# Optimization experiments

Measured on AMD Instinct MI355X. Metric: run time of the kernel, lower is better.

## Reference

```python
"""Hybrid bidirectional encoder layer with parallel head groups (Hymba-style).

Each layer is a single mixer sub-layer with sandwich RMSNorm:
  h   = RMSNorm_pre(x)
  z   = h @ W_in          (one combined projection, columns split among head groups)
  A   = MLA attention head group (low-rank q / kv compression, decoupled shared rotary key,
        bidirectional softmax over all positions, swept in 128-query blocks)
  B   = S5 head group (32 channel groups of 16 -> 64-dim complex diagonal state each,
        ZOH discretisation, forward + backward associative scans with separate parameters,
        Re(C h) + D u, then GELU + GLU)
  each branch: RMSNorm(branch) * SiLU(gate)   (gates come from the same projection)
  out = concat(A, B) @ W_out ;  x <- x + RMSNorm_post(out)

Inputs: x (BATCH, SEQ, D_MODEL) float32, positions (BATCH, SEQ) int32, per-layer
parameters stacked with leading DEPTH axis. Output: (BATCH, SEQ, D_MODEL).
"""
import math
import jax, jax.numpy as jnp
from jax import lax
import numpy as np

D_MODEL = 1024
BATCH = 32
SEQ = 2048
DEPTH = 1

D_MIX = D_MODEL
ATTN_WIDTH = D_MIX // 2
SSM_WIDTH = D_MIX - ATTN_WIDTH
QK_NOPE_DIM = 128
QK_ROPE_DIM = 64
V_HEAD_DIM = 128
N_ATTN_HEADS = ATTN_WIDTH // V_HEAD_DIM
Q_RANK = D_MODEL // 4
KV_RANK = D_MODEL // 8
ROPE_THETA = 10000.0
Q_BLOCK = 128
SSM_GROUP_CH = 16
SSM_GROUPS = SSM_WIDTH // SSM_GROUP_CH
SSM_STATE = 64
DT_MIN = 1e-3
DT_MAX = 1e-1
EPS = 1e-6
SPLITS = (Q_RANK, KV_RANK, QK_ROPE_DIM, ATTN_WIDTH, SSM_WIDTH, SSM_WIDTH)
D_IN = sum(SPLITS)


def _rms_norm(x, g):
    xf = x.astype(jnp.float32)
    y = xf * lax.rsqrt(jnp.mean(xf * xf, axis=-1, keepdims=True) + EPS)
    return (y * g.astype(jnp.float32)).astype(x.dtype)


def _rope_tables(positions, dim):
    inv_freq = ROPE_THETA ** (-jnp.arange(0, dim, 2, dtype=jnp.float32) / dim)
    ang = positions.astype(jnp.float32)[..., None] * inv_freq
    return jnp.cos(ang), jnp.sin(ang)


def _apply_rope(t, cos, sin):
    tf = t.astype(jnp.float32)
    t1, t2 = jnp.split(tf, 2, axis=-1)
    return jnp.concatenate([t1 * cos - t2 * sin, t1 * sin + t2 * cos], axis=-1).astype(t.dtype)


def _mla_attention(z_q, z_kv, z_kr, positions, q_norm_g, w_uq, kv_norm_g, w_ukv):
    """Bidirectional multi-head latent attention. Returns (B, S, N_ATTN_HEADS*V_HEAD_DIM)."""
    bsz, seq, _ = z_q.shape
    q = (_rms_norm(z_q, q_norm_g) @ w_uq).reshape(bsz, seq, N_ATTN_HEADS, QK_NOPE_DIM + QK_ROPE_DIM)
    q_nope, q_rope = q[..., :QK_NOPE_DIM], q[..., QK_NOPE_DIM:]
    kv = (_rms_norm(z_kv, kv_norm_g) @ w_ukv).reshape(bsz, seq, N_ATTN_HEADS, QK_NOPE_DIM + V_HEAD_DIM)
    k_nope, v = kv[..., :QK_NOPE_DIM], kv[..., QK_NOPE_DIM:]
    cos, sin = _rope_tables(positions, QK_ROPE_DIM)
    q_rope = _apply_rope(q_rope, cos[:, :, None, :], sin[:, :, None, :])
    k_rope = _apply_rope(z_kr, cos, sin)
    n_blocks = seq // Q_BLOCK
    scale = (QK_NOPE_DIM + QK_ROPE_DIM) ** -0.5

    def to_blocks(t):
        return t.reshape(bsz, n_blocks, Q_BLOCK, *t.shape[2:]).swapaxes(0, 1)

    def attend_block(args):
        qn, qr = args
        s = (jnp.einsum('bqhd,bkhd->bhqk', qn, k_nope, preferred_element_type=jnp.float32)
             + jnp.einsum('bqhr,bkr->bhqk', qr, k_rope, preferred_element_type=jnp.float32))
        p = jax.nn.softmax(s * scale, axis=-1).astype(v.dtype)
        return jnp.einsum('bhqk,bkhd->bqhd', p, v)

    o = lax.map(attend_block, (to_blocks(q_nope), to_blocks(q_rope)))
    return o.swapaxes(0, 1).reshape(bsz, seq, N_ATTN_HEADS * V_HEAD_DIM)


def _diag_scan_op(e_i, e_j):
    a_i, b_i = e_i
    a_j, b_j = e_j
    return a_j * a_i, a_j * b_i + b_j


def _s5_bidirectional(u, lam_re, lam_im, log_dt, b_re, b_im, c_re, c_im, d_skip):
    """u: (B, S, SSM_WIDTH). Per-direction params: lam (2,G,P), log_dt (2,G),
    b (2,G,P,H), c (2,G,H,P); d_skip (SSM_WIDTH,). Returns (B, S, SSM_WIDTH)."""
    bsz, seq, _ = u.shape
    u_t = u.astype(jnp.float32).reshape(bsz, seq, SSM_GROUPS, SSM_GROUP_CH).transpose(1, 0, 2, 3)
    u_c = u_t.astype(jnp.complex64)
    y = jnp.zeros_like(u_t)
    for direction, reverse in ((0, False), (1, True)):
        lam = lax.complex(jnp.minimum(lam_re[direction].astype(jnp.float32), -1e-4),
                          lam_im[direction].astype(jnp.float32))
        dt = jnp.exp(log_dt[direction].astype(jnp.float32))[:, None]
        lam_bar = jnp.exp(lam * dt)
        b = lax.complex(b_re[direction].astype(jnp.float32), b_im[direction].astype(jnp.float32))
        b_bar = ((lam_bar - 1.0) / lam)[..., None] * b
        c = lax.complex(c_re[direction].astype(jnp.float32), c_im[direction].astype(jnp.float32))
        bu = jnp.einsum('sbgh,gph->sbgp', u_c, b_bar)
        a = jnp.broadcast_to(lam_bar, (seq, 1, SSM_GROUPS, SSM_STATE))
        _, h = lax.associative_scan(_diag_scan_op, (a, bu), reverse=reverse, axis=0)
        y = y + jnp.real(jnp.einsum('sbgp,ghp->sbgh', h, c))
    y = y + d_skip.astype(jnp.float32).reshape(SSM_GROUPS, SSM_GROUP_CH) * u_t
    return y.transpose(1, 0, 2, 3).reshape(bsz, seq, SSM_WIDTH).astype(u.dtype)


def setup_inputs(seed: int = 0) -> dict:
    key = jax.random.key(seed)
    ks = jax.random.split(key, 24)
    f32 = jnp.float32
    L, G, P, H = DEPTH, SSM_GROUPS, SSM_STATE, SSM_GROUP_CH

    def nrm(k, shape, std):
        return jax.random.normal(k, shape, f32) * std

    def gain(k, n):
        return 1.0 + 0.05 * jax.random.normal(k, (L, n), f32)

    x = jax.random.normal(ks[0], (BATCH, SEQ, D_MODEL), f32)
    inc = jax.random.randint(ks[1], (BATCH, SEQ), 1, 3, dtype=jnp.int32)
    positions = jnp.cumsum(inc, axis=1, dtype=jnp.int32) - 1
    n_idx = jnp.arange(P, dtype=f32)
    lam_re = -0.5 + 0.01 * jax.random.normal(ks[2], (L, 2, G, P), f32)
    lam_im = math.pi * n_idx + 0.01 * jax.random.normal(ks[3], (L, 2, G, P), f32)
    log_dt = jax.random.uniform(ks[4], (L, 2, G), f32, math.log(DT_MIN), math.log(DT_MAX))
    return {
        "x": x,
        "positions": positions,
        "pre_norm_g": gain(ks[5], D_MODEL),
        "w_in": nrm(ks[6], (L, D_MODEL, D_IN), D_MODEL ** -0.5),
        "q_norm_g": gain(ks[7], Q_RANK),
        "w_uq": nrm(ks[8], (L, Q_RANK, N_ATTN_HEADS * (QK_NOPE_DIM + QK_ROPE_DIM)), Q_RANK ** -0.5),
        "kv_norm_g": gain(ks[9], KV_RANK),
        "w_ukv": nrm(ks[10], (L, KV_RANK, N_ATTN_HEADS * (QK_NOPE_DIM + V_HEAD_DIM)), KV_RANK ** -0.5),
        "attn_out_g": gain(ks[11], ATTN_WIDTH),
        "s5_lam_re": lam_re,
        "s5_lam_im": lam_im,
        "s5_log_dt": log_dt,
        "s5_b_re": nrm(ks[12], (L, 2, G, P, H), (2.0 * H) ** -0.5),
        "s5_b_im": nrm(ks[13], (L, 2, G, P, H), (2.0 * H) ** -0.5),
        "s5_c_re": nrm(ks[14], (L, 2, G, H, P), (2.0 * P) ** -0.5),
        "s5_c_im": nrm(ks[15], (L, 2, G, H, P), (2.0 * P) ** -0.5),
        "s5_d": nrm(ks[16], (L, SSM_WIDTH), 1.0),
        "w_glu": nrm(ks[17], (L, SSM_WIDTH, SSM_WIDTH), SSM_WIDTH ** -0.5),
        "b_glu": nrm(ks[18], (L, SSM_WIDTH), 0.02),
        "ssm_out_g": gain(ks[19], SSM_WIDTH),
        "w_out": nrm(ks[20], (L, D_MIX, D_MODEL), D_MIX ** -0.5),
        "post_norm_g": gain(ks[21], D_MODEL),
    }


def reference(x, positions, pre_norm_g, w_in, q_norm_g, w_uq, kv_norm_g, w_ukv, attn_out_g,
              s5_lam_re, s5_lam_im, s5_log_dt, s5_b_re, s5_b_im, s5_c_re, s5_c_im, s5_d,
              w_glu, b_glu, ssm_out_g, w_out, post_norm_g):
    split_points = list(np.cumsum(SPLITS)[:-1])
    for l in range(DEPTH):
        h = _rms_norm(x, pre_norm_g[l])
        z = h @ w_in[l]
        z_q, z_kv, z_kr, g_attn, u_ssm, g_ssm = jnp.split(z, split_points, axis=-1)
        attn = _mla_attention(z_q, z_kv, z_kr, positions, q_norm_g[l], w_uq[l], kv_norm_g[l], w_ukv[l])
        attn = _rms_norm(attn, attn_out_g[l]) * jax.nn.silu(g_attn)
        ssm = _s5_bidirectional(u_ssm, s5_lam_re[l], s5_lam_im[l], s5_log_dt[l], s5_b_re[l], s5_b_im[l],
                                s5_c_re[l], s5_c_im[l], s5_d[l])
        ssm = jax.nn.gelu(ssm)
        ssm = ssm * jax.nn.sigmoid(ssm @ w_glu[l] + b_glu[l])
        ssm = _rms_norm(ssm, ssm_out_g[l]) * jax.nn.silu(g_ssm)
        mixed = jnp.concatenate([attn, ssm], axis=-1) @ w_out[l]
        x = x + _rms_norm(mixed, post_norm_g[l])
    return x
```

## Files before the change

kernel.hip:

```cpp
#include <hip/hip_runtime.h>
#include <hip/hip_cooperative_groups.h>
#include <stdint.h>
#include <cstdio>

typedef unsigned short bf16_t;
typedef short bf16x8 __attribute__((ext_vector_type(8)));
typedef short s16x4 __attribute__((ext_vector_type(4)));
typedef float f32x16 __attribute__((ext_vector_type(16)));
typedef float f32x4 __attribute__((ext_vector_type(4)));
typedef float f32x2 __attribute__((ext_vector_type(2)));
typedef unsigned u32x4 __attribute__((ext_vector_type(4)));
typedef unsigned u32x2 __attribute__((ext_vector_type(2)));

__device__ __forceinline__ float bf2f(bf16_t v) { return __uint_as_float(((unsigned)v) << 16); }
__device__ __forceinline__ bf16_t f2bf(float f) { unsigned u = __float_as_uint(f); u += 0x7fffu + ((u >> 16) & 1u); return (bf16_t)(u >> 16); }
__device__ __forceinline__ unsigned pack2(float lo, float hi) { unsigned r; asm("v_cvt_pk_bf16_f32 %0, %1, %2" : "=v"(r) : "v"(lo), "v"(hi)); return r; }
__device__ __forceinline__ float sigmoid_f(float v) { return __builtin_amdgcn_rcpf(1.f + __builtin_amdgcn_exp2f(-1.4426950408889634f * v)); }
__device__ __forceinline__ float silu_f(float v) { return v * sigmoid_f(v); }
__device__ __forceinline__ float gelu_tanh_f(float v) {
  const float u2 = 1.5957691216057308f * v * fmaf(0.044715f * v, v, 1.f);
  return v * sigmoid_f(u2);
}

__device__ __forceinline__ int opaque(int x) { asm volatile("" : "+v"(x)); return x; }
constexpr int NB = 32, SEQ = 2048, DM = 1024, NTOK = NB * SEQ;
constexpr int QR = 256, KVR = 128, ROPE = 64, AW = 512, SW = 512, DIN = 1984, DINP = 2048;
constexpr int NH = 4, DQK = 192, DV = 128;
constexpr int SG = 32, SH = 16, SP = 64;
constexpr float EPS = 1e-6f;
constexpr int C_ZQ = 0, C_ZKV = 256, C_ZKR = 384, C_GA = 448, C_US = 960, C_GS = 1472;

constexpr size_t al256(size_t x) { return (x + 255) / 256 * 256; }
constexpr size_t WS_WIN = 0;
constexpr size_t WS_WUQ = WS_WIN + (size_t)DINP * DM * 2;
constexpr size_t WS_WUKV = WS_WUQ + (size_t)768 * 256 * 2;
constexpr size_t WS_WGLU = WS_WUKV + (size_t)1024 * 128 * 2;
constexpr size_t WS_WOUT = WS_WGLU + (size_t)512 * 512 * 2;
constexpr size_t WS_S5P = WS_WOUT + (size_t)1024 * 1024 * 2;
constexpr size_t WS_S5MQ = WS_S5P + (size_t)32 * 256 * 256 * 2;
constexpr size_t WS_S5LT = WS_S5MQ + (size_t)32 * 256 * 512 * 2;
constexpr size_t WS_ROPE = al256(WS_S5LT + (size_t)32 * 2 * 64 * 2 * 4);
constexpr size_t WS_RSX = WS_ROPE + (size_t)NTOK * 64 * 4;
constexpr size_t WS_RSQ = WS_RSX + (size_t)NTOK * 4;
constexpr size_t WS_RSKV = WS_RSQ + (size_t)NTOK * 4;
constexpr size_t WS_GAT = WS_RSKV + (size_t)NTOK * 4;
constexpr size_t WS_GSS = WS_GAT + (size_t)NTOK * 512 * 2;
constexpr size_t WS_US = WS_GSS + (size_t)NTOK * 512 * 2;
constexpr size_t WS_Q = WS_US + (size_t)NTOK * 512 * 2;
constexpr size_t WS_K = WS_Q + (size_t)NTOK * NH * DQK * 2;
constexpr size_t WS_V = WS_K + (size_t)NTOK * NH * DQK * 2;
constexpr size_t WS_XB = WS_V + (size_t)NTOK * NH * DV * 2;
constexpr size_t WS_ZQ = WS_XB + (size_t)NTOK * DM * 2;
constexpr size_t WS_ZKV = WS_ZQ + (size_t)NTOK * 256 * 2;
constexpr size_t WS_O = WS_ZKV + (size_t)NTOK * 128 * 2;
constexpr size_t WS_YS = WS_O + (size_t)NTOK * 512 * 2;
constexpr size_t WS_SCR = WS_YS + (size_t)NTOK * 512 * 2;
constexpr size_t WS_BAR = WS_SCR + (size_t)256 * 393216;
constexpr size_t WS_SSA = WS_BAR + 4096;
constexpr size_t WS_END = WS_SSA + (size_t)NTOK * 16;
constexpr size_t WS_AMIX = WS_XB;
constexpr size_t WS_MIXED = WS_Q;
static_assert(WS_END <= (size_t)1024 * 1024 * 1024, "workspace exceeds 1 GiB");
static_assert((size_t)NTOK * 1024 * 4 <= WS_XB - WS_Q, "mixed alias too large");

struct Params {
  const float* x; const int* pos; const float* pre_g; const float* w_in; const float* q_g; const float* w_uq; const float* kv_g; const float* w_ukv;
  const float* ao_g; const float* lam_re; const float* lam_im; const float* log_dt; const float* b_re; const float* b_im; const float* c_re; const float* c_im;
  const float* s5d; const float* w_glu; const float* b_glu; const float* so_g; const float* w_out; const float* post_g;
  float* out; char* ws;
};
__device__ __forceinline__ void transpose_tile(const float* __restrict__ src, int Nsrc, const float* __restrict__ g0, const float* __restrict__ g1, int gsplit,
                                               bf16_t* __restrict__ dst, int K, int n0, int k0, float* tile, bool tiled = false) {
  const int tid = threadIdx.x;
  const int c = tid & 63, r0 = tid >> 6, n = n0 + c;
  float v[8], gg[8];
#pragma unroll
  for (int i = 0; i < 8; ++i) { const int k = k0 + r0 + 8 * i; v[i] = (n < Nsrc) ? src[(size_t)k * Nsrc + n] : 0.f; gg[i] = g0 ? (k < gsplit ? g0[k] : g1[k - gsplit]) : 1.f; }
#pragma unroll
  for (int i = 0; i < 8; ++i) tile[(r0 + 8 * i) * 65 + c] = v[i] * gg[i];
  __syncthreads();
#pragma unroll
  for (int i = 0; i < 8; ++i) { const int rr = r0 + 8 * i, n = n0 + rr, k = k0 + c;
    const size_t di = tiled ? ((size_t)((n >> 8) * (K >> 5) + (k >> 5)) * 8192 + (size_t)(n & 255) * 32 + (k & 31)) : ((size_t)n * K + k);
    dst[di] = f2bf(tile[c * 65 + rr]); }
  __syncthreads();
}

__device__ void prep_xconv(const Params& p, int slot0, int myslots, int nslot);
__device__ void prep_s5_group(const Params& p, int g, int half, char* lds);
__device__ void prep_phase(const Params& p, int bid, int nblk, float* tile) {
  char* ws = p.ws;
  const int tid = threadIdx.x;
  int wb = bid, nwb = nblk;
  const bool split = (nblk >= 128), s5blk = split && bid < 64;
  if (split) { if (s5blk) { prep_s5_group(p, bid >> 1, bid & 1, (char*)tile); return; } wb = bid - 64; nwb = nblk - 64; }
  else { for (int j = bid; j < 64; j += nblk) prep_s5_group(p, j >> 1, j & 1, (char*)tile); }
  const int T_IN = 32 * 16, T_UQ = 12 * 4, T_UKV = 16 * 2, T_GLU = 8 * 8, T_OUT = 16 * 16;
  const int TT = T_IN + T_UQ + T_UKV + T_GLU + T_OUT;
  for (int j = wb; j < TT; j += nwb) {
    int t = j;
    if (t < T_IN) { transpose_tile(p.w_in, DIN, p.pre_g, p.pre_g, 1 << 30, (bf16_t*)(ws + WS_WIN), DM, (t % 32) * 64, (t / 32) * 64, tile, true); continue; }
    t -= T_IN;
    if (t < T_UQ) { transpose_tile(p.w_uq, 768, p.q_g, p.q_g, 1 << 30, (bf16_t*)(ws + WS_WUQ), 256, (t % 12) * 64, (t / 12) * 64, tile); continue; }
    t -= T_UQ;
    if (t < T_UKV) { transpose_tile(p.w_ukv, 1024, p.kv_g, p.kv_g, 1 << 30, (bf16_t*)(ws + WS_WUKV), 128, (t % 16) * 64, (t / 16) * 64, tile); continue; }
    t -= T_UKV;
    if (t < T_GLU) { transpose_tile(p.w_glu, 512, nullptr, nullptr, 0, (bf16_t*)(ws + WS_WGLU), 512, (t % 8) * 64, (t / 8) * 64, tile); continue; }
    t -= T_GLU;
    transpose_tile(p.w_out, 1024, p.ao_g, p.so_g, 512, (bf16_t*)(ws + WS_WOUT), 1024, (t % 16) * 64, (t / 16) * 64, tile);
  }
  {
    float* rope = (float*)(ws + WS_ROPE);
    const int c = tid & 31;
    const float inv = powf(10000.f, -(float)(2 * c) / 64.f);
    const size_t stride = (size_t)nwb * 512;
    for (size_t i0 = (size_t)wb * 512 + tid; i0 < (size_t)NTOK * 32; i0 += 4 * stride) {
      int ps[4];
#pragma unroll
      for (int u = 0; u < 4; ++u) { const size_t i = i0 + u * stride; ps[u] = (i < (size_t)NTOK * 32) ? p.pos[i >> 5] : 0; }
#pragma unroll
      for (int u = 0; u < 4; ++u) { const size_t i = i0 + u * stride;
        if (i < (size_t)NTOK * 32) { const float ang = (float)ps[u] * inv; const double a = (double)ang, k = rint(a * 0.15915494309189535);
          const float r = (float)(a - k * 6.283185307179586); *(f32x2*)(rope + i * 2) = (f32x2){cosf(r), sinf(r)}; } }
    }
  }
  prep_xconv(p, wb, 1, nwb);
}

__device__ void prep_s5_group(const Params& p, int g, int half, char* lds) {
  f32x2* pw = (f32x2*)lds;
  f32x2* bb = (f32x2*)(lds + 17408);
  float* kt = (float*)(lds + 17408 + 16384);
  f32x2* cc = (f32x2*)(lds + 17408 + 16384 + 32768);
  const int tid = threadIdx.x, nt = blockDim.x;
  f32x2* cf = (f32x2*)(lds + 17408 + 16384 + 32768 + 16384);
  for (int i = tid; i < 128; i += nt) {
    const int dir = i >> 6, pp = i & 63;
    const double lr = (double)fminf(p.lam_re[(dir * SG + g) * SP + pp], -1e-4f), li = (double)p.lam_im[(dir * SG + g) * SP + pp];
    const double dt = exp((double)p.log_dt[dir * SG + g]);
    const double zr = lr * dt, zi = li * dt, er = exp(zr), br_ = er * cos(zi), bi_ = er * sin(zi);
    double wr = 1.0, wi = 0.0;
    for (int t = 0; t <= 16; ++t) { pw[i * 17 + t] = (f32x2){(float)wr, (float)wi}; const double nr = wr * br_ - wi * bi_, ni = wr * bi_ + wi * br_; wr = nr; wi = ni; }
    const double ar = br_ - 1.0, ai = bi_, den = lr * lr + li * li;
    cf[i] = (f32x2){(float)((ar * lr + ai * li) / den), (float)((ai * lr - ar * li) / den)};
  }
  __syncthreads();
  for (int i = tid; i < 128 * 16; i += nt) {
    const int dp = i >> 4, h = i & 15, dir = dp >> 6, pp = dp & 63;
    const f32x2 c = cf[dp];
    const float br = p.b_re[((dir * SG + g) * SP + pp) * SH + h], bi = p.b_im[((dir * SG + g) * SP + pp) * SH + h];
    bb[i] = (f32x2){c[0] * br - c[1] * bi, c[0] * bi + c[1] * br};
  }
  for (int i = tid; i < 2048; i += nt) { const int dir = i >> 10, h = (i >> 6) & 15, pp = i & 63;
    cc[i] = (f32x2){p.c_re[((dir * SG + g) * SH + h) * SP + pp], p.c_im[((dir * SG + g) * SH + h) * SP + pp]}; }
  __syncthreads();
  if (half == 0)
  for (int i = tid; i < 512; i += nt) {
    const int dir = i >> 8, tau = (i >> 4) & 15, h = i & 15;
    float s[16];
#pragma unroll
    for (int h2 = 0; h2 < 16; ++h2) s[h2] = 0.f;
    for (int pp = 0; pp < 64; ++pp) {
      const f32x2 c = cc[(dir * 16 + h) * 64 + pp], w = pw[(dir * 64 + pp) * 17 + tau];
      const float er = c[0] * w[0] - c[1] * w[1], ei = c[0] * w[1] + c[1] * w[0];
#pragma unroll
      for (int h2 = 0; h2 < 16; ++h2) { const f32x2 b = bb[(dir * 64 + pp) * 16 + h2]; s[h2] += er * b[0] - ei * b[1]; }
    }
#pragma unroll
    for (int h2 = 0; h2 < 16; ++h2) kt[i * 16 + h2] = s[h2];
  }
  __syncthreads();
  bf16_t* P = (bf16_t*)(p.ws + WS_S5P) + (size_t)g * 65536;
  if (half == 1)
  for (int i = tid; i < 65536; i += nt) {
    const int n = i >> 8, k = i & 255, dir = n >> 7, pp = (n & 127) >> 1, ri = n & 1, s = k >> 4, h2 = k & 15;
    const f32x2 w = pw[(dir * 64 + pp) * 17 + (dir ? s : 15 - s)], b = bb[(dir * 64 + pp) * 16 + h2];
    P[i] = f2bf(ri ? (w[0] * b[1] + w[1] * b[0]) : (w[0] * b[0] - w[1] * b[1]));
  }
  bf16_t* MQ = (bf16_t*)(p.ws + WS_S5MQ) + (size_t)g * 131072;
  for (int i = tid; i < 131072; i += nt) {
    const int n = i >> 9, k = i & 511, ii = n >> 4, h = n & 15;
    if ((k < 256) != (half == 0)) continue;
    float v;
    if (k < 256) { const int s = k >> 4, h2 = k & 15;
      if (ii > s) v = kt[((0 * 16 + (ii - s)) * 16 + h) * 16 + h2];
      else if (ii < s) v = kt[((1 * 16 + (s - ii)) * 16 + h) * 16 + h2];
      else v = kt[((0 * 16 + 0) * 16 + h) * 16 + h2] + kt[((1 * 16 + 0) * 16 + h) * 16 + h2];
    } else { const int kk = k - 256, dir = kk >> 7, pp = (kk & 127) >> 1, ri = kk & 1;
      const f32x2 c = cc[(dir * 16 + h) * 64 + pp], w = pw[(dir * 64 + pp) * 17 + (dir ? 16 - ii : ii + 1)];
      v = ri ? -(c[0] * w[1] + c[1] * w[0]) : (c[0] * w[0] - c[1] * w[1]);
    }
    MQ[i] = f2bf(v);
  }
  f32x2* LT = (f32x2*)(p.ws + WS_S5LT) + g * 128;
  if (half == 1) for (int i = tid; i < 128; i += nt) LT[i] = pw[i * 17 + 16];
  __syncthreads();
}

__device__ void prep_xconv(const Params& p, int slot0, int myslots, int nslot) {
  char* ws = p.ws;
  const int tid = opaque(threadIdx.x);

    bf16_t* xb = (bf16_t*)(ws + WS_XB); float* rsx = (float*)(ws + WS_RSX);
    const int lane = tid & 63, w = tid >> 6;
#pragma unroll 1
    for (int sl = 0; sl < myslots; ++sl)
#pragma unroll 1
    for (int v0 = ((slot0 + sl) * 8 + w) * 4; v0 < NTOK; v0 += nslot * 8 * 4) {
      const int tv = v0 >> 8, itv = tv >> 5, rest = tv & 31, r0 = ((32 * (rest >> 2) + 4 * (7 - itv) + (rest & 3)) << 8) + (v0 & 255);
      f32x4 v[4][4];
#pragma unroll
      for (int u = 0; u < 4; ++u)
#pragma unroll
        for (int i = 0; i < 4; ++i) v[u][i] = __builtin_nontemporal_load((const f32x4*)(p.x + (size_t)(r0 + u) * DM + i * 256 + lane * 4));
#pragma unroll
      for (int u = 0; u < 4; ++u) {
        float s = 0.f;
#pragma unroll
        for (int i = 0; i < 4; ++i) s += v[u][i][0] * v[u][i][0] + v[u][i][1] * v[u][i][1] + v[u][i][2] * v[u][i][2] + v[u][i][3] * v[u][i][3];
#pragma unroll
        for (int o = 32; o > 0; o >>= 1) s += __shfl_xor(s, o);
        if (lane == 0) rsx[r0 + u] = rsqrtf(s * (1.f / DM) + EPS);
#pragma unroll
        for (int i = 0; i < 4; ++i) { const u32x2 o2 = {pack2(v[u][i][0], v[u][i][1]), pack2(v[u][i][2], v[u][i][3])}; const int row = r0 + u, col = i * 256 + lane * 4;
          *(u32x2*)(xb + (size_t)((row >> 8) * 32 + (col >> 5)) * 8192 + (size_t)(row & 255) * 32 + (col & 31)) = o2; }
      }
    }
}

constexpr int GEMM_LDS = 131072;
#define LDS_BARRIER() do { asm volatile("s_waitcnt lgkmcnt(0)" ::: "memory"); __builtin_amdgcn_s_barrier(); } while (0)
__device__ __forceinline__ int lds_off(int row, int chunk) { return row * 128 + ((chunk ^ ((row >> 1) & 7)) << 4); }

struct GemmRegs { u32x4 ra[4], rb[4]; };
struct GNext { const bf16_t* A; int lda; size_t gs, kts; const bf16_t* B; int ldb; size_t ktsB; int krot, nk; };
__device__ __forceinline__ void gemm256(const bf16_t* __restrict__ A1, int lda1, size_t gs1, size_t ktsA1, int nk1, const bf16_t* __restrict__ A2, int lda2, size_t gs2, size_t ktsA2, int nk2,
                                        const bf16_t* __restrict__ Bt, int ldb, size_t ktsB, char* lds, f32x16 (&acc)[2][4], GemmRegs& G, bool pre, int krot = 0, bool keep_acc = false) {
  const int tid = opaque(threadIdx.x), lane = tid & 63, w = tid >> 6, wm = w >> 2, wn = w & 3, l31 = lane & 31, hi = lane >> 5;
  const int srow = tid >> 3, sch = tid & 7, nk = nk1 + nk2;
  if (!keep_acc) {
#pragma unroll
    for (int nt = 0; nt < 2; ++nt)
#pragma unroll
      for (int mt = 0; mt < 4; ++mt)
#pragma unroll
        for (int r = 0; r < 16; ++r) acc[nt][mt][r] = 0.f;
  }
  const int soff = lds_off(srow, sch);
  const int xoff = (128 * wm + l31) * 128, woff = 32768 + (64 * wn + l31) * 128, swz = (l31 >> 1) & 7;
#define GLOAD(kt) do { const int kq = krot ? (((kt) + krot) & (nk - 1)) : (kt); const bf16_t* Ap; int lda; if (kq < nk1) { Ap = A1 + (size_t)kq * ktsA1 + (sch >> 1) * gs1; lda = lda1; } else { Ap = A2 + (size_t)(kq - nk1) * ktsA2 + (sch >> 1) * gs2; lda = lda2; } \
    _Pragma("unroll") for (int i = 0; i < 4; ++i) G.ra[i] = *(const u32x4*)(Ap + (size_t)(srow + 64 * i) * lda + (sch & 1) * 8); \
    _Pragma("unroll") for (int i = 0; i < 4; ++i) G.rb[i] = *(const u32x4*)(Bt + (size_t)(srow + 64 * i) * ldb + (size_t)kq * ktsB + sch * 8); } while (0)
#define SWRITE(st) do { char* base = lds + (st) * 65536 + soff; \
    _Pragma("unroll") for (int i = 0; i < 4; ++i) { *(u32x4*)(base + 8192 * i) = G.ra[i]; *(u32x4*)(base + 32768 + 8192 * i) = G.rb[i]; } } while (0)
  if (!pre) GLOAD(0);
  SWRITE(0); __syncthreads();
#pragma unroll 1
  for (int kt = 0; kt < nk; ++kt) {
    if (kt + 1 < nk) GLOAD(kt + 1);;
    const char* sb = lds + (kt & 1) * 65536;
#pragma unroll
    for (int ks = 0; ks < 4; ++ks) {
      const int co = ((2 * ks + hi) ^ swz) << 4;
      bf16x8 xf[4], wf[2];
#pragma unroll
      for (int mt = 0; mt < 4; ++mt) xf[mt] = *(const bf16x8*)(sb + xoff + mt * 4096 + co);
#pragma unroll
      for (int nt = 0; nt < 2; ++nt) wf[nt] = *(const bf16x8*)(sb + woff + nt * 4096 + co);
#pragma unroll
      for (int nt = 0; nt < 2; ++nt)
#pragma unroll
        for (int mt = 0; mt < 4; ++mt) acc[nt][mt] = __builtin_amdgcn_mfma_f32_32x32x16_bf16(wf[nt], xf[mt], acc[nt][mt], 0, 0, 0);
    }
    if (kt + 1 < nk) SWRITE((kt + 1) & 1);
    __syncthreads();
  }
#undef GLOAD
#undef SWRITE
}

__device__ __forceinline__ void dma16g(const void* gsrc, unsigned lds_dst) {
  unsigned keep;
  asm volatile("s_mov_b32 %0, m0\n\ts_mov_b32 m0, %2\n\ts_nop 0\n\tglobal_load_lds_dwordx4 %1, off\n\ts_mov_b32 m0, %0" : "=&s"(keep) : "v"(gsrc), "s"(lds_dst) : "memory");
}
__device__ __forceinline__ int sw4(int b) { return (0x78 >> (2 * b)) & 3; }
__device__ __forceinline__ void gemm256_dma(const bf16_t* __restrict__ A1, int lda1, size_t gs1, size_t ktsA1, int nk1, const bf16_t* __restrict__ A2, int lda2, size_t gs2, size_t ktsA2, int nk2,
                                        const bf16_t* __restrict__ Bt, int ldb, size_t ktsB, char* lds, f32x4 (&acc)[4][8], int krot = 0, bool keep_acc = false, const float* resc = nullptr, size_t hsA = 32, size_t hsB = 32) {
  const int tid = opaque(threadIdx.x), lane = tid & 63, w = __builtin_amdgcn_readfirstlane(tid >> 6), wm = w >> 2, wn = w & 3, l15 = lane & 15;
  const int nk = nk1 + nk2, ns = 2 * nk;
  if (!keep_acc) {
#pragma unroll
    for (int nt = 0; nt < 4; ++nt)
#pragma unroll
      for (int mt = 0; mt < 8; ++mt) acc[nt][mt] = (f32x4){0.f, 0.f, 0.f, 0.f};
  }
  const int rb0 = 16 * w + (lane >> 2), rb1 = 16 * (w + 8) + (lane >> 2);
  const int c0 = (lane & 3) ^ sw4((rb0 >> 2) & 3), c1 = (lane & 3) ^ sw4((rb1 >> 2) & 3);
  const unsigned ldsb = (unsigned)(uintptr_t)lds;
#define DMA_SETUP(st_) const int st3_ = (st_), t64_ = st3_ >> 1, hf_ = st3_ & 1, kq_ = krot ? (resc ? ((t64_ & (nk >> 1)) | ((t64_ + krot) & ((nk >> 1) - 1))) : ((t64_ + krot) & (nk - 1))) : t64_; \
    const bf16_t* Ap_; int lda_; size_t gs_; if (kq_ < nk1) { Ap_ = A1 + (size_t)kq_ * ktsA1; lda_ = lda1; gs_ = gs1; } else { Ap_ = A2 + (size_t)(kq_ - nk1) * ktsA2; lda_ = lda2; gs_ = gs2; } \
    const unsigned sb3_ = ldsb + (st3_ & 3) * 32768; const bf16_t* Bp_ = Bt + (size_t)kq_ * ktsB + hf_ * hsB;
#define DMA_PIECE(q) do { if (more) { \
    if ((q) == 0) dma16g(Ap_ + (size_t)rb0 * lda_ + (size_t)hf_ * hsA + (size_t)(c0 >> 1) * gs_ + (c0 & 1) * 8, __builtin_amdgcn_readfirstlane(sb3_ + w * 1024)); \
    if ((q) == 1) dma16g(Ap_ + (size_t)rb1 * lda_ + (size_t)hf_ * hsA + (size_t)(c1 >> 1) * gs_ + (c1 & 1) * 8, __builtin_amdgcn_readfirstlane(sb3_ + (w + 8) * 1024)); \
    if ((q) == 2) dma16g(Bp_ + (size_t)rb0 * ldb + c0 * 8, __builtin_amdgcn_readfirstlane(sb3_ + 16384 + w * 1024)); \
    if ((q) == 3) dma16g(Bp_ + (size_t)rb1 * ldb + c1 * 8, __builtin_amdgcn_readfirstlane(sb3_ + 16384 + (w + 8) * 1024)); } } while (0)
  const int co = (((lane >> 4) ^ sw4(l15 >> 2)) << 4), xoff = (128 * wm + l15) * 64 + co, woff = 16384 + (64 * wn + l15) * 64 + co;
  { const bool more = true; { DMA_SETUP(0) DMA_PIECE(0); DMA_PIECE(1); DMA_PIECE(2); DMA_PIECE(3); } { DMA_SETUP(1) DMA_PIECE(0); DMA_PIECE(1); DMA_PIECE(2); DMA_PIECE(3); } { DMA_SETUP(2) DMA_PIECE(0); DMA_PIECE(1); DMA_PIECE(2); DMA_PIECE(3); } }
#define MMA8(NT) do { _Pragma("unroll") for (int mt = 0; mt < 8; ++mt) acc[NT][mt] = __builtin_amdgcn_mfma_f32_16x16x32_bf16(wf[NT], xf[mt], acc[NT][mt], 0, 0, 0); } while (0)
#pragma unroll 1
  for (int st = 0; st < ns; ++st) {
    if (st + 2 < ns) asm volatile("s_waitcnt vmcnt(8)" ::: "memory"); else if (st + 1 < ns) asm volatile("s_waitcnt vmcnt(4)" ::: "memory"); else asm volatile("s_waitcnt vmcnt(0)" ::: "memory");
    __builtin_amdgcn_s_barrier();
    const bool more = st + 3 < ns;
    DMA_SETUP(st + 3)
    if (resc && st == (ns >> 1)) {
#pragma unroll
      for (int nt = 0; nt < 4; ++nt)
#pragma unroll
        for (int mt = 0; mt < 8; ++mt)
#pragma unroll
          for (int r = 0; r < 4; ++r) acc[nt][mt][r] *= resc[mt];
    }
    const char* sb = lds + (st & 3) * 32768;
    bf16x8 xf[8], wf[4];
    wf[0] = *(const bf16x8*)(sb + woff);
#pragma unroll
    for (int mt = 0; mt < 8; ++mt) xf[mt] = *(const bf16x8*)(sb + xoff + mt * 1024);
#pragma unroll
    for (int nt = 1; nt < 4; ++nt) wf[nt] = *(const bf16x8*)(sb + woff + nt * 1024);
    MMA8(0);
    __builtin_amdgcn_sched_barrier(0); DMA_PIECE(0); __builtin_amdgcn_sched_barrier(0);
    MMA8(1);
    __builtin_amdgcn_sched_barrier(0); DMA_PIECE(1); __builtin_amdgcn_sched_barrier(0);
    MMA8(2);
    __builtin_amdgcn_sched_barrier(0); DMA_PIECE(2); __builtin_amdgcn_sched_barrier(0);
    MMA8(3);
    __builtin_amdgcn_sched_barrier(0); DMA_PIECE(3); __builtin_amdgcn_sched_barrier(0);
    asm volatile("s_waitcnt lgkmcnt(0)" ::: "memory");
  }
#undef DMA_SETUP
#undef DMA_PIECE
#undef MMA8
  __syncthreads();
}

__device__ __forceinline__ void gemm_preload(const GNext nxt, GemmRegs& G) {
  if (!nxt.A) return;
  const int tid = opaque(threadIdx.x), srow = tid >> 3, sch = tid & 7;
  const int kq = nxt.krot ? (nxt.krot & (nxt.nk - 1)) : 0;
  const bf16_t* Ap = nxt.A + (size_t)kq * nxt.kts + (sch >> 1) * nxt.gs;
#pragma unroll
  for (int i = 0; i < 4; ++i) G.ra[i] = *(const u32x4*)(Ap + (size_t)(srow + 64 * i) * nxt.lda + (sch & 1) * 8);
#pragma unroll
  for (int i = 0; i < 4; ++i) G.rb[i] = *(const u32x4*)(nxt.B + (size_t)(srow + 64 * i) * nxt.ldb + (size_t)kq * nxt.ktsB + sch * 8);
}

__device__ __forceinline__ void tile_put(char* lds, int row, int col, unsigned w0, unsigned w1) {
  const u32x2 v = {w0, w1};
  *(u32x2*)(lds + row * 512 + ((((col >> 3) ^ row) & 31) << 4) + ((col & 7) << 1)) = v;
}
__device__ __forceinline__ u32x4 tile_get(const char* lds, int row, int chunk) { return *(const u32x4*)(lds + row * 512 + (((chunk ^ row) & 31) << 4)); }
__device__ __forceinline__ void st16(bf16_t* d, u32x4 v, bool nt) {
  if (nt) __builtin_nontemporal_store(v, (u32x4*)d);
  else *(u32x4*)d = v;
}
__device__ __forceinline__ void tile_out(const char* lds, bf16_t* base, size_t ld, int nrep, size_t rstride, bool wt = false) {
  const int tid = threadIdx.x, chunk = tid & 31, r0 = tid >> 5;
#pragma unroll 1
  for (int hb = 0; hb < 2; ++hb) {
    u32x4 v[8];
#pragma unroll
    for (int i = 0; i < 8; ++i) v[i] = tile_get(lds, r0 + 16 * (8 * hb + i), chunk);
#pragma unroll
    for (int i = 0; i < 8; ++i) {
      bf16_t* d = base + (size_t)(r0 + 16 * (8 * hb + i)) * ld;
      st16(d, v[i], wt);
      if (nrep > 1) { st16(d + rstride, v[i], wt); st16(d + 2 * rstride, v[i], wt); st16(d + 3 * rstride, v[i], wt); }
    }
  }
}
#ifndef WT_STORES
#define WT_STORES 0
#endif
constexpr int LX_RSX = GEMM_LDS, LX_SSQ = GEMM_LDS + 1024  , LX_SSKV = GEMM_LDS + 5120  , LX_END = GEMM_LDS + 7168;

__device__ __forceinline__ int crow(int r, int hi) { return (r & 3) + 8 * (r >> 2) + 4 * hi; }

__device__ void phase1_win(const Params& p, int mtile, int ntile, char* lds, int krot) {
  char* ws = p.ws;
  const int tid = threadIdx.x;
  const int m0 = mtile * 256, bat = m0 / SEQ, s0 = m0 % SEQ;
  float* rsx = (float*)(lds + LX_RSX); float* ssq = (float*)(lds + LX_SSQ); float* sskv = (float*)(lds + LX_SSKV);
  bf16_t* xb = (bf16_t*)(ws + WS_XB); bf16_t* zq = (bf16_t*)(ws + WS_ZQ); bf16_t* zkv = (bf16_t*)(ws + WS_ZKV);
  bf16_t* gat = (bf16_t*)(ws + WS_GAT); bf16_t* gss = (bf16_t*)(ws + WS_GSS); bf16_t* us = (bf16_t*)(ws + WS_US);
  bf16_t* Q = (bf16_t*)(ws + WS_Q); bf16_t* Kf = (bf16_t*)(ws + WS_K); bf16_t* V = (bf16_t*)(ws + WS_V);
  const float* rope = (const float*)(ws + WS_ROPE);
  { const int tp = opaque(tid); if (tp < 256) rsx[tp] = ((const float*)(ws + WS_RSX))[m0 + tp]; }
  __syncthreads();
  f32x4 acc[4][8];
  {
    const int n0 = ntile * 256;
    gemm256_dma(xb + (size_t)mtile * 16 * 16384, 32, 16, 16384, 16, xb, 32, 16, 16384, 0, (const bf16_t*)(ws + WS_WIN) + (size_t)ntile * 16 * 16384, 32, 16384, lds, acc, krot, false, nullptr, 8192, 8192);
    {
      const int tid_o = opaque(threadIdx.x), lane_o = tid_o & 63, l15 = lane_o & 15, q4 = lane_o >> 4, w = tid_o >> 6, wm = w >> 2, wn = w & 3;
      const int cb = n0 + 64 * wn;
      if (cb == C_ZKR) {
#pragma unroll
        for (int mt = 0; mt < 8; ++mt) {
          const int rl = 128 * wm + 16 * mt + l15;
          const float rs = rsx[rl];
          const float* rp = rope + ((size_t)(m0 + rl) * 32 + 4 * q4) * 2;
#pragma unroll
          for (int nt = 0; nt < 2; ++nt) {
            const f32x4 t0 = *(const f32x4*)(rp + 32 * nt), t1 = *(const f32x4*)(rp + 32 * nt + 4);
            const float cs[4] = {t0[0], t0[2], t1[0], t1[2]}, sn[4] = {t0[1], t0[3], t1[1], t1[3]};
            float o1[4], o2[4];
#pragma unroll
            for (int e = 0; e < 4; ++e) { const float a = acc[nt][mt][e] * rs, bb = acc[nt + 2][mt][e] * rs; o1[e] = a * cs[e] - bb * sn[e]; o2[e] = a * sn[e] + bb * cs[e]; }
            tile_put(lds, rl, 64 * wn + 16 * nt + 4 * q4, pack2(o1[0], o1[1]), pack2(o1[2], o1[3]));
            tile_put(lds, rl, 64 * wn + 32 + 16 * nt + 4 * q4, pack2(o2[0], o2[1]), pack2(o2[2], o2[3]));
          }
          if (mt & 1) __builtin_amdgcn_sched_barrier(0);
        }
      } else if (cb < C_ZKR) {
#pragma unroll
        for (int mt = 0; mt < 8; ++mt) {
          const int rl = 128 * wm + 16 * mt + l15;
          const float rs = rsx[rl];
          float sq = 0.f;
#pragma unroll
          for (int nt = 0; nt < 4; ++nt) {
            float v[4];
#pragma unroll
            for (int e = 0; e < 4; ++e) { v[e] = acc[nt][mt][e] * rs; sq += v[e] * v[e]; }
            tile_put(lds, rl, 64 * wn + 16 * nt + 4 * q4, pack2(v[0], v[1]), pack2(v[2], v[3]));
          }
          sq += __shfl_xor(sq, 16); sq += __shfl_xor(sq, 32);
          if (q4 == 0) { if (cb < C_ZKV) ssq[wn * 256 + rl] = sq; else sskv[wn * 256 + rl] = sq; }
          if (mt & 1) __builtin_amdgcn_sched_barrier(0);
        }
      } else if (cb < DIN) {
        const bool gate = !(cb >= C_US && cb < C_GS);
#pragma unroll
        for (int mt = 0; mt < 8; ++mt) {
          const int rl = 128 * wm + 16 * mt + l15;
          const float rs = rsx[rl];
#pragma unroll
          for (int nt = 0; nt < 4; ++nt) {
            float v[4];
#pragma unroll
            for (int e = 0; e < 4; ++e) { v[e] = acc[nt][mt][e] * rs; if (gate) v[e] = silu_f(v[e]); }
            tile_put(lds, rl, 64 * wn + 16 * nt + 4 * q4, pack2(v[0], v[1]), pack2(v[2], v[3]));
          }
          if (mt & 1) __builtin_amdgcn_sched_barrier(0);
        }
      }
    }
    __syncthreads();
    {
      const int col = n0 + (opaque(tid) & 31) * 8;
      bf16_t* base = nullptr; size_t ld = 0; int nrep = 1;
      if (col < C_ZKV) { base = zq + (size_t)m0 * 256 + col; ld = 256; }
      else if (col < C_ZKR) { base = zkv + (size_t)m0 * 128 + (col - C_ZKV); ld = 128; }
      else if (col < C_GA) { base = Kf + (((size_t)bat * NH) * SEQ + s0) * DQK + 128 + (col - C_ZKR); ld = DQK; nrep = 4; }
      else if (col < C_US) { base = gat + (size_t)m0 * 512 + (col - C_GA); ld = 512; }
      else if (col < C_GS) { const int cc = col - C_US; base = us + ((size_t)(cc >> 4) * NTOK + m0) * 16 + (cc & 15); ld = 16; }
      else if (col < DIN) { base = gss + (size_t)m0 * 512 + (col - C_GS); ld = 512; }
      if (base) tile_out(lds, base, ld, nrep, (size_t)SEQ * DQK, (col >= C_GA && col < C_US) || col >= C_GS);
    }
    __syncthreads();
  }
}

__device__ void phase1_up(const Params& p, int mtile, int which, char* lds, bool partials) {
  GemmRegs G;
  char* ws = p.ws;
  const int tid = threadIdx.x, lane = tid & 63, w = tid >> 6, wm = w >> 2, wn = w & 3;
  const int m0 = mtile * 256, bat = m0 / SEQ, s0 = m0 % SEQ;
  float* ssqp = (float*)(lds + LX_SSQ); float* sskp = (float*)(lds + LX_SSKV); float* ssq = (float*)(lds + LX_END); float* sskv = (float*)(lds + LX_END + 1024);
  bf16_t* zq = (bf16_t*)(ws + WS_ZQ); bf16_t* zkv = (bf16_t*)(ws + WS_ZKV);
  bf16_t* Q = (bf16_t*)(ws + WS_Q); bf16_t* Kf = (bf16_t*)(ws + WS_K); bf16_t* V = (bf16_t*)(ws + WS_V);
  const float* rope = (const float*)(ws + WS_ROPE);
  if (partials) { const int tp = opaque(tid); if (tp < 256) { ssq[tp] = ssqp[tp] + ssqp[256 + tp] + ssqp[512 + tp] + ssqp[768 + tp]; sskv[tp] = sskp[tp] + sskp[256 + tp]; } }
  else {
    const int lane_s = opaque(lane);
#pragma unroll 1
    for (int rr = 0; rr < 32; rr += 8) {
      u32x2 a[8]; unsigned b[8];
#pragma unroll
      for (int u = 0; u < 8; ++u) { const size_t row = m0 + w * 32 + rr + u; a[u] = *(const u32x2*)(zq + row * 256 + lane_s * 4); b[u] = *(const unsigned*)(zkv + row * 128 + lane_s * 2); }
#pragma unroll
      for (int u = 0; u < 8; ++u) {
        const float q0 = __uint_as_float(a[u][0] << 16), q1 = __uint_as_float(a[u][0] & 0xffff0000u), q2 = __uint_as_float(a[u][1] << 16), q3 = __uint_as_float(a[u][1] & 0xffff0000u);
        const float k0 = __uint_as_float(b[u] << 16), k1 = __uint_as_float(b[u] & 0xffff0000u);
        float sq = q0 * q0 + q1 * q1 + q2 * q2 + q3 * q3, sk = k0 * k0 + k1 * k1;
#pragma unroll
        for (int o = 32; o > 0; o >>= 1) { sq += __shfl_xor(sq, o); sk += __shfl_xor(sk, o); }
        if (lane == 0) { ssq[w * 32 + rr + u] = sq; sskv[w * 32 + rr + u] = sk; }
      }
    }
  }
  __syncthreads();
  f32x16 acc[2][4];
  if (which & 1) {
#pragma unroll 1
    for (int ntile = 0; ntile < 3; ++ntile) {
      const int n0 = ntile * 256;
      const bf16_t* wuq = (const bf16_t*)(ws + WS_WUQ);
      const GNext nx = (ntile < 2) ? GNext{zq + (size_t)m0 * 256, 256, 16, 64, wuq + (size_t)(n0 + 256) * 256, 256, 64, 0, 4}
                     : ((which & 2) ? GNext{zkv + (size_t)m0 * 128, 128, 16, 64, (const bf16_t*)(ws + WS_WUKV), 128, 64, 0, 2} : GNext{nullptr, 0, 0, 0, nullptr, 0, 0, 0, 0});
      gemm256(zq + (size_t)m0 * 256, 256, 16, 64, 4, zq, 256, 16, 64, 0, wuq + (size_t)n0 * 256, 256, 64, lds, acc, G, ntile > 0);
      {
        const int lane_o = opaque(lane), l31 = lane_o & 31, hi = lane_o >> 5;
        const int cb = n0 + 64 * wn, d0 = cb % DQK;
#pragma unroll
        for (int mt = 0; mt < 4; ++mt) {
          const int rl = 128 * wm + 32 * mt + l31;
          const float rs = rsqrtf(ssq[rl] * (1.f / 256.f) + EPS);
          if (d0 == 128) {
            const float* rp = rope + ((size_t)(m0 + rl) * 32 + 4 * hi) * 2;
#pragma unroll
            for (int q = 0; q < 4; ++q) {
              const f32x4 t0 = *(const f32x4*)(rp + 16 * q), t1 = *(const f32x4*)(rp + 16 * q + 4);
              const float cs[4] = {t0[0], t0[2], t1[0], t1[2]}, sn[4] = {t0[1], t0[3], t1[1], t1[3]};
              float o1[4], o2[4];
#pragma unroll
              for (int e = 0; e < 4; ++e) { const float a = acc[0][mt][4 * q + e] * rs, bb = acc[1][mt][4 * q + e] * rs; o1[e] = a * cs[e] - bb * sn[e]; o2[e] = a * sn[e] + bb * cs[e]; }
              tile_put(lds, rl, 64 * wn + 8 * q + 4 * hi, pack2(o1[0], o1[1]), pack2(o1[2], o1[3]));
              tile_put(lds, rl, 64 * wn + 32 + 8 * q + 4 * hi, pack2(o2[0], o2[1]), pack2(o2[2], o2[3]));
            }
          } else {
#pragma unroll
            for (int nt = 0; nt < 2; ++nt)
#pragma unroll
              for (int q = 0; q < 4; ++q)
                tile_put(lds, rl, 64 * wn + 32 * nt + 8 * q + 4 * hi, pack2(acc[nt][mt][4 * q] * rs, acc[nt][mt][4 * q + 1] * rs), pack2(acc[nt][mt][4 * q + 2] * rs, acc[nt][mt][4 * q + 3] * rs));
          }
          __builtin_amdgcn_sched_barrier(0);
        }
      }
      gemm_preload(nx, G);
      __syncthreads();
      { const int col = n0 + (opaque(tid) & 31) * 8, h = col / DQK, d = col % DQK;
        tile_out(lds, Q + (((size_t)bat * NH + h) * SEQ + s0) * DQK + d, DQK, 1, 0, false); }
      __syncthreads();
    }
  }
  if (which & 2) {
#pragma unroll 1
    for (int ntile = 0; ntile < 4; ++ntile) {
      const int n0 = ntile * 256;
      const bf16_t* wukv = (const bf16_t*)(ws + WS_WUKV);
      const GNext nx = (ntile < 3) ? GNext{zkv + (size_t)m0 * 128, 128, 16, 64, wukv + (size_t)(n0 + 256) * 128, 128, 64, 0, 2} : GNext{nullptr, 0, 0, 0, nullptr, 0, 0, 0, 0};
      gemm256(zkv + (size_t)m0 * 128, 128, 16, 64, 2, zkv, 128, 16, 64, 0, wukv + (size_t)n0 * 128, 128, 64, lds, acc, G, ntile > 0 || (which & 1));
      {
        const int lane_o = opaque(lane), l31 = lane_o & 31, hi = lane_o >> 5;
#pragma unroll
        for (int mt = 0; mt < 4; ++mt) {
          const int rl = 128 * wm + 32 * mt + l31;
          const float rs = rsqrtf(sskv[rl] * (1.f / 128.f) + EPS);
#pragma unroll
          for (int nt = 0; nt < 2; ++nt)
#pragma unroll
            for (int q = 0; q < 4; ++q)
              tile_put(lds, rl, 64 * wn + 32 * nt + 8 * q + 4 * hi, pack2(acc[nt][mt][4 * q] * rs, acc[nt][mt][4 * q + 1] * rs), pack2(acc[nt][mt][4 * q + 2] * rs, acc[nt][mt][4 * q + 3] * rs));
          __builtin_amdgcn_sched_barrier(0);
        }
      }
      gemm_preload(nx, G);
      __syncthreads();
      { const int col = n0 + (opaque(tid) & 31) * 8, h = col >> 8, d = col & 255;
        bf16_t* base = (d < 128) ? Kf + (((size_t)bat * NH + h) * SEQ + s0) * DQK + d : V + (((size_t)bat * NH + h) * SEQ + s0) * DV + (d - 128);
        tile_out(lds, base, (d < 128) ? DQK : DV, 1, 0, false); }
      __syncthreads();
    }
  }
  __syncthreads();
}
#ifndef P3_ROT
#define P3_ROT 1
#endif
constexpr int L3_SSA = GEMM_LDS  , L3_SSS = GEMM_LDS + 1024  , L3_SSM = GEMM_LDS + 5120  ;

__device__ void phase3_tile(const Params& p, int mtile, char* lds) {
  GemmRegs G;
  char* ws = p.ws;
  const int tid = threadIdx.x, lane = tid & 63, w = tid >> 6, wm = w >> 2, wn = w & 3;
  const int m0 = mtile * 256;
  float* ssa = (float*)(lds + L3_SSA); float* sss = (float*)(lds + L3_SSS); float* ssm = (float*)(lds + L3_SSM);
  const bf16_t* ys = (const bf16_t*)(ws + WS_YS);
  const bf16_t* gat = (const bf16_t*)(ws + WS_GAT); const bf16_t* gss = (const bf16_t*)(ws + WS_GSS);
  bf16_t* amix = (bf16_t*)(ws + WS_AMIX); bf16_t* mixed = (bf16_t*)(ws + WS_MIXED);
  f32x16 acc[2][4];
  f32x4 acc4[4][8];
#pragma unroll 1
  for (int ntile = 0; ntile < 2; ++ntile) {
    const int n0 = ntile * 256;
    const bf16_t* wglu = (const bf16_t*)(ws + WS_WGLU); const bf16_t* wout = (const bf16_t*)(ws + WS_WOUT);
    const int rot3 = P3_ROT ? ((blockIdx.x >> 3) & 7) : 0;
    const GNext nxg = (ntile == 0) ? GNext{ys + (size_t)m0 * 16, 16, (size_t)NTOK * 16, 4 * ((size_t)NTOK * 16), wglu + (size_t)256 * 512, 512, 64, rot3, 8}
                                   : GNext{nullptr, 0, 0, 0, nullptr, 0, 0, 0, 0};
    gemm256(ys + (size_t)m0 * 16, 16, (size_t)NTOK * 16, 4 * ((size_t)NTOK * 16), 8, ys, 16, 16, 64, 0, wglu + (size_t)n0 * 512, 512, 64, lds, acc, G, ntile > 0, rot3);
    {
      const int lane_o = opaque(lane), l31 = lane_o & 31, hi = lane_o >> 5;
      const int cb = n0 + 64 * wn;
#pragma unroll
      for (int mt = 0; mt < 4; ++mt) {
        const int rl = 128 * wm + 32 * mt + l31, row = m0 + rl;
        float sq = 0.f;
#pragma unroll
        for (int nt = 0; nt < 2; ++nt)
#pragma unroll
          for (int q = 0; q < 4; ++q) {
            const int col = cb + 32 * nt + 8 * q + 4 * hi;
            const f32x4 bg = *(const f32x4*)(p.b_glu + col);
            const u32x2 yv = *(const u32x2*)(ys + ((size_t)(col >> 4) * NTOK + row) * 16 + (col & 15));
            const float y[4] = {__uint_as_float(yv[0] << 16), __uint_as_float(yv[0] & 0xffff0000u), __uint_as_float(yv[1] << 16), __uint_as_float(yv[1] & 0xffff0000u)};
            float v[4];
            const u32x2 gv = *(const u32x2*)(gss + (size_t)row * 512 + col);
            const float gg[4] = {__uint_as_float(gv[0] << 16), __uint_as_float(gv[0] & 0xffff0000u), __uint_as_float(gv[1] << 16), __uint_as_float(gv[1] & 0xffff0000u)};
#pragma unroll
            for (int e = 0; e < 4; ++e) { v[e] = y[e] * sigmoid_f(acc[nt][mt][4 * q + e] + bg[e]); sq += v[e] * v[e]; v[e] *= gg[e]; }
            tile_put(lds, rl, 64 * wn + 32 * nt + 8 * q + 4 * hi, pack2(v[0], v[1]), pack2(v[2], v[3]));
          }
        sq += __shfl_xor(sq, 32);
        if (hi == 0) { if (ntile == 0) sss[wn * 256 + rl] = sq; else sss[wn * 256 + rl] += sq; }
        __builtin_amdgcn_sched_barrier(0);
      }
    }
    gemm_preload(nxg, G);
    __syncthreads();
    tile_out(lds, amix + (size_t)m0 * 1024 + 512 + n0 + (opaque(tid) & 31) * 8, 1024, 1, 0);
    __syncthreads();
  }
  __syncthreads();
#pragma unroll 1
  for (int ntile = 0; ntile < 4; ++ntile) {
    const int n0 = ntile * 256;
    float resc[8];
    {
      const int lane_r = opaque(lane), l15r = lane_r & 15;
#pragma unroll
      for (int mt = 0; mt < 8; ++mt) {
        const int rl = 128 * wm + 16 * mt + l15r;
        const f32x4 sa = *(const f32x4*)((const float*)(ws + WS_SSA) + (size_t)(m0 + rl) * 4);
        const float ra = rsqrtf((sa[0] + sa[1] + sa[2] + sa[3]) * (1.f / 512.f) + EPS);
        resc[mt] = ra / rsqrtf((sss[rl] + sss[256 + rl] + sss[512 + rl] + sss[768 + rl]) * (1.f / 512.f) + EPS);
      }
    }
    const bf16_t* wout = (const bf16_t*)(ws + WS_WOUT);
    const int rot3 = P3_ROT ? ((blockIdx.x >> 3) & 7) : 0;
    gemm256_dma(amix + (size_t)m0 * 1024, 1024, 16, 64, 16, amix, 1024, 16, 64, 0, wout + (size_t)n0 * 1024, 1024, 64, lds, acc4, rot3, false, resc);
    {
      const int lane_o = opaque(lane), l15 = lane_o & 15, q4 = lane_o >> 4;
#pragma unroll
      for (int mt = 0; mt < 8; ++mt) {
        const int rl = 128 * wm + 16 * mt + l15;
        const float rsv = rsqrtf((sss[rl] + sss[256 + rl] + sss[512 + rl] + sss[768 + rl]) * (1.f / 512.f) + EPS);
        float sq = 0.f;
#pragma unroll
        for (int nt = 0; nt < 4; ++nt) {
          float v[4];
#pragma unroll
          for (int e = 0; e < 4; ++e) { v[e] = acc4[nt][mt][e] * rsv; sq += v[e] * v[e]; }
          tile_put(lds, rl, 64 * wn + 16 * nt + 4 * q4, pack2(v[0], v[1]), pack2(v[2], v[3]));
        }
        sq += __shfl_xor(sq, 16); sq += __shfl_xor(sq, 32);
        if (q4 == 0) { if (ntile == 0) ssm[wn * 256 + rl] = sq; else ssm[wn * 256 + rl] += sq; }
        if (mt & 1) __builtin_amdgcn_sched_barrier(0);
      }
    }
    __syncthreads();
    tile_out(lds, mixed + (size_t)m0 * 1024 + n0 + (opaque(tid) & 31) * 8, 1024, 1, 0);
    __syncthreads();
  }
  {
    const int tid_o = opaque(tid), c8 = (tid_o & 127) * 8;
    const f32x4 g0 = *(const f32x4*)(p.post_g + c8), g1 = *(const f32x4*)(p.post_g + c8 + 4);
#pragma unroll 1
    for (int r0 = tid_o >> 7; r0 < 256; r0 += 16) {
      bf16x8 mv[4]; f32x4 xa[4], xc[4];
#pragma unroll
      for (int u2 = 0; u2 < 4; ++u2) { const size_t row = m0 + r0 + 4 * u2; mv[u2] = *(const bf16x8*)(mixed + row * 1024 + c8); xa[u2] = __builtin_nontemporal_load((const f32x4*)(p.x + row * DM + c8)); xc[u2] = __builtin_nontemporal_load((const f32x4*)(p.x + row * DM + c8 + 4)); }
#pragma unroll
      for (int u2 = 0; u2 < 4; ++u2) {
        const int rl = r0 + 4 * u2;
        const float rs = rsqrtf((ssm[rl] + ssm[256 + rl] + ssm[512 + rl] + ssm[768 + rl]) * (1.f / DM) + EPS);
        f32x4 oa, oc;
#pragma unroll
        for (int e = 0; e < 4; ++e) { oa[e] = xa[u2][e] + bf2f((bf16_t)mv[u2][e]) * rs * g0[e]; oc[e] = xc[u2][e] + bf2f((bf16_t)mv[u2][4 + e]) * rs * g1[e]; }
        __builtin_nontemporal_store(oa, (f32x4*)(p.out + (size_t)(m0 + rl) * DM + c8)); __builtin_nontemporal_store(oc, (f32x4*)(p.out + (size_t)(m0 + rl) * DM + c8 + 4));
      }
    }
  }
  __syncthreads();
}
#ifndef ATT_LATE
#define ATT_LATE 1
#endif
#ifndef ATT_ROT
#define ATT_ROT 0
#endif
namespace att {
constexpr int NW = 8, QBLK = 32, KVBLK = 64;
constexpr float SCALE = 0.07216878364870322f;
constexpr float THR = 8.f;
constexpr int SHM_V = KVBLK * DV * 2, SHM_K = KVBLK * DQK * 2, LDS_ATTN = 2 * SHM_V + 2 * SHM_K + NW * 64 * 4;
#define SBAR() __builtin_amdgcn_sched_barrier(0)
__device__ __forceinline__ unsigned cvtpk(float lo, float hi) { unsigned r; asm volatile("v_cvt_pk_bf16_f32 %0, %1, %2" : "=v"(r) : "v"(lo), "v"(hi)); return r; }
__device__ __forceinline__ void dma16(const void* gsrc, unsigned lds_dst) {
  unsigned keep;
  asm volatile("s_mov_b32 %0, m0\n\ts_mov_b32 m0, %2\n\ts_nop 0\n\tglobal_load_lds_dwordx4 %1, off\n\ts_mov_b32 m0, %0" : "=&s"(keep) : "v"(gsrc), "s"(lds_dst) : "memory");
}
__device__ __forceinline__ int koff(int row, int c) { return row * 384 + ((c ^ ((row >> 1) & 7)) << 4); }

__device__ __forceinline__ void partialSM(f32x16& p0, f32x16& p1, float& m_reg, float& mn, float& alpha) {
  constexpr float C = SCALE * 1.4426950408889634f;
  float pmax = p0[0];
#pragma unroll
  for (int r = 1; r < 16; ++r) pmax = fmaxf(pmax, p0[r]);
#pragma unroll
  for (int r = 0; r < 16; ++r) pmax = fmaxf(pmax, p1[r]);
  { auto rr = __builtin_amdgcn_permlane32_swap(__float_as_uint(pmax), __float_as_uint(pmax), false, false);
    pmax = fmaxf(__uint_as_float(rr[0]), __uint_as_float(rr[1])); }
  if (__builtin_expect(__all(pmax - m_reg <= THR / SCALE), 1)) { mn = m_reg; alpha = 1.f; }
  else { mn = fmaxf(m_reg, pmax); alpha = __builtin_amdgcn_exp2f((m_reg - mn) * C); m_reg = mn; }
  const float mnC = -mn * C;
#pragma unroll
  for (int r = 0; r < 16; ++r) p0[r] = fmaf(p0[r], C, mnC);
#pragma unroll
  for (int r = 0; r < 16; ++r) p1[r] = fmaf(p1[r], C, mnC);
#pragma unroll
  for (int r = 0; r < 16; ++r) p0[r] = __builtin_amdgcn_exp2f(p0[r]);
}
__device__ __forceinline__ void finishSM(f32x16& p0, f32x16& p1, float alpha, float& l_reg, bf16x8& pa0, bf16x8& pa1, bf16x8& pa2, bf16x8& pa3) {
#pragma unroll
  for (int r = 0; r < 16; ++r) p1[r] = __builtin_amdgcn_exp2f(p1[r]);
  float ps = 0;
#pragma unroll
  for (int r = 0; r < 16; ++r) ps += p0[r];
#pragma unroll
  for (int r = 0; r < 16; ++r) ps += p1[r];
  { auto rr = __builtin_amdgcn_permlane32_swap(__float_as_uint(ps), __float_as_uint(ps), false, false);
    ps = __uint_as_float(rr[0]) + __uint_as_float(rr[1]); }
  l_reg = l_reg * alpha + ps;
#define PK4(P, BASE, OUT) do { unsigned a0 = cvtpk(P[BASE + 0], P[BASE + 1]), a1 = cvtpk(P[BASE + 2], P[BASE + 3]);   \
    unsigned b0 = cvtpk(P[BASE + 4], P[BASE + 5]), b1 = cvtpk(P[BASE + 6], P[BASE + 7]);                              \
    auto r0 = __builtin_amdgcn_permlane32_swap(a0, b0, false, false); auto r1 = __builtin_amdgcn_permlane32_swap(a1, b1, false, false); \
    u32x4 w = {r0[0], r1[0], r0[1], r1[1]}; OUT = *reinterpret_cast<bf16x8*>(&w); } while (0)
  PK4(p0, 0, pa0); PK4(p0, 8, pa1); PK4(p1, 0, pa2); PK4(p1, 8, pa3);
#undef PK4
}
__device__ __forceinline__ void qkt(f32x16& p0, f32x16& p1, const char* Ks, const bf16x8* qr, int r32, int hi) {
#pragma unroll
  for (int r = 0; r < 16; ++r) { p0[r] = 0.f; p1[r] = 0.f; }
  const int sw = (r32 >> 1) & 7; const char* k0p = Ks + r32 * 384; const char* k1p = k0p + 32 * 384;
#pragma unroll
  for (int d0 = 0; d0 < 12; ++d0) { const int off = ((2 * d0 + hi) ^ sw) << 4;
    const bf16x8 b0 = *reinterpret_cast<const bf16x8*>(k0p + off);
    const bf16x8 b1 = *reinterpret_cast<const bf16x8*>(k1p + off);
    p0 = __builtin_amdgcn_mfma_f32_32x32x16_bf16(b0, qr[d0], p0, 0, 0, 0);
    p1 = __builtin_amdgcn_mfma_f32_32x32x16_bf16(b1, qr[d0], p1, 0, 0, 0);
    if ((d0 & 3) == 3) SBAR(); }
}
__device__ __forceinline__ int v_st(int k, int c) { const int kk = (k & ~0xC) | ((k & 4) << 1) | ((k & 8) >> 1); return ((kk >> 3) * 4 + (c >> 5)) * 512 + ((kk & 7) * 32 + (c & 31)) * 2; }
__device__ __forceinline__ int v_rd_base(int lane) { return ((lane & 3) << 3) | (((lane >> 2) & 3) << 6) | (((lane >> 4) & 1) << 5) | (((lane >> 5) & 1) << 8); }
constexpr int v_rd_off(int d0, int ks, int half) { return d0 * 512 + ks * 4096 + half * 2048; }
template <int OFF> __device__ __forceinline__ s16x4 tr_read(int vb) {
  s16x4 r; asm volatile("ds_read_b64_tr_b16 %0, %1 offset:%2" : "=&v"(r) : "v"(vb), "i"(OFF) : "memory"); return r;
}
template <int D0> __device__ __forceinline__ void pv_one(f32x16& od, int vb, bf16x8 pa0, bf16x8 pa1, bf16x8 pa2, bf16x8 pa3) {
  const s16x4 l0 = tr_read<v_rd_off(D0, 0, 0)>(vb), h0 = tr_read<v_rd_off(D0, 0, 1)>(vb), l1 = tr_read<v_rd_off(D0, 1, 0)>(vb), h1 = tr_read<v_rd_off(D0, 1, 1)>(vb);
  const s16x4 l2 = tr_read<v_rd_off(D0, 2, 0)>(vb), h2 = tr_read<v_rd_off(D0, 2, 1)>(vb), l3 = tr_read<v_rd_off(D0, 3, 0)>(vb), h3 = tr_read<v_rd_off(D0, 3, 1)>(vb);
  asm volatile("s_waitcnt lgkmcnt(0)" ::: "memory"); SBAR();
#define PK(L, H) (bf16x8){L[0], L[1], L[2], L[3], H[0], H[1], H[2], H[3]}
  od = __builtin_amdgcn_mfma_f32_32x32x16_bf16(pa0, PK(l0, h0), od, 0, 0, 0);
  od = __builtin_amdgcn_mfma_f32_32x32x16_bf16(pa1, PK(l1, h1), od, 0, 0, 0);
  od = __builtin_amdgcn_mfma_f32_32x32x16_bf16(pa2, PK(l2, h2), od, 0, 0, 0);
  od = __builtin_amdgcn_mfma_f32_32x32x16_bf16(pa3, PK(l3, h3), od, 0, 0, 0);
#undef PK
}
__device__ __forceinline__ void pv_d0(f32x16* o, int vb, bf16x8 pa0, bf16x8 pa1, bf16x8 pa2, bf16x8 pa3) {
  pv_one<0>(o[0], vb, pa0, pa1, pa2, pa3); pv_one<1>(o[1], vb, pa0, pa1, pa2, pa3); pv_one<2>(o[2], vb, pa0, pa1, pa2, pa3); pv_one<3>(o[3], vb, pa0, pa1, pa2, pa3);
}

__device__ __forceinline__ void unit(const bf16_t* __restrict__ Qb, const bf16_t* __restrict__ Kh, const bf16_t* __restrict__ Vh, bf16_t* __restrict__ Ob, const bf16_t* __restrict__ Gb, float* __restrict__ Sb, char* lds, int j0 = 0) {
  const int tid = threadIdx.x, wid = __builtin_amdgcn_readfirstlane(tid >> 6), lane = tid & 63, r32 = lane & 31, hi = lane >> 5;
  char* V_lds = lds; char* K_lds = lds + 2 * SHM_V;
  float* wsf = (float*)(lds + 2 * SHM_V + 2 * SHM_K) + wid * 64; float* li_l = wsf; float* al_l = wsf + 32;
  float m_reg = -1e30f, l_reg = 0; f32x16 o[4]; bf16x8 qr[12];
#pragma unroll
  for (int d = 0; d < 4; ++d)
#pragma unroll
    for (int r = 0; r < 16; ++r) o[d][r] = 0.f;
  const bf16_t* Qw = Qb + (size_t)(wid * QBLK + r32) * DQK + hi * 8;
#pragma unroll
  for (int d0 = 0; d0 < 12; ++d0) qr[d0] = *reinterpret_cast<const bf16x8*>(Qw + d0 * 16);
#pragma unroll
  for (int d0 = 0; d0 < 12; ++d0) asm volatile("" : "+v"(qr[d0]));
  unsigned ksrc[3], vsrc[2];
#pragma unroll
  for (int i = 0; i < 3; ++i) { const int s = (i * 8 + wid) * 64 + lane, row = s / 24, cp = s - row * 24, c = (cp & ~7) | ((cp & 7) ^ ((row >> 1) & 7)); ksrc[i] = row * DQK + c * 8; }
#pragma unroll
  for (int i = 0; i < 2; ++i) { const int s = (i * 8 + wid) * 64 + lane, sub = s >> 5, within = s & 31, kk = (sub >> 2) * 8 + (within >> 2);
    const int k = (kk & ~0xC) | ((kk & 4) << 1) | ((kk & 8) >> 1), c = (sub & 3) * 32 + (within & 3) * 8; vsrc[i] = k * DV + c; }
  const unsigned ldsb = (unsigned)(uintptr_t)lds;
  const int vb0 = (int)(uintptr_t)V_lds + v_rd_base(lane);
#define KDMA(b, k0) do { const int k0_ = (k0), b_ = (b); _Pragma("unroll") for (int q_ = 0; q_ < 3; ++q_) dma16(Kh + (size_t)k0_ * DQK + ksrc[q_], __builtin_amdgcn_readfirstlane(ldsb + 2 * SHM_V + b_ * SHM_K + (q_ * 8 + wid) * 1024)); } while (0)
#define VDMA(b, k0) do { const int k0_ = (k0), b_ = (b); _Pragma("unroll") for (int q_ = 0; q_ < 2; ++q_) dma16(Vh + (size_t)k0_ * DV + vsrc[q_], __builtin_amdgcn_readfirstlane(ldsb + b_ * SHM_V + (q_ * 8 + wid) * 1024)); } while (0)
#define VMWAIT(n) asm volatile("s_waitcnt vmcnt(" #n ")" ::: "memory")
#define RESC(a) do { if (__any((a) < 1.f)) { if (hi == 0) al_l[r32] = (a); asm volatile("s_waitcnt lgkmcnt(0)" ::: "memory"); \
    _Pragma("unroll") for (int d = 0; d < 4; ++d) _Pragma("unroll") for (int r = 0; r < 16; ++r) o[d][r] *= al_l[crow(r, hi)]; } } while (0)
  f32x16 p0, p1; float mn, al; bf16x8 pa0, pa1, pa2, pa3; constexpr int NT = SEQ / KVBLK;
  const bool late = (ATT_LATE) && wid >= 4;
#define XPH(b) do { SBAR(); __builtin_amdgcn_s_setprio(1); qkt(p0, p1, K_lds + (b) * SHM_K, qr, r32, hi); __builtin_amdgcn_s_setprio(0); partialSM(p0, p1, m_reg, mn, al); SBAR(); } while (0)
#define YPH(b) do { SBAR(); RESC(al); finishSM(p0, p1, al, l_reg, pa0, pa1, pa2, pa3); SBAR(); __builtin_amdgcn_s_setprio(1); pv_d0(o, vb0 + (b) * SHM_V, pa0, pa1, pa2, pa3); __builtin_amdgcn_s_setprio(0); SBAR(); } while (0)
#define TILE(t) ((((t) + j0) & (NT - 1)) * KVBLK)
  KDMA(0, TILE(0)); VDMA(0, TILE(0)); VMWAIT(0); __syncthreads();
  if (late) { KDMA(1, TILE(1)); VMWAIT(3); __syncthreads(); }
#pragma unroll 1
  for (int i = 0; i < NT; ++i) {
    const int buf = i & 1;
    if (!late) { if (i + 1 < NT) { KDMA(buf ^ 1, TILE(i + 1)); } } else { if (i + 1 < NT) { VDMA(buf ^ 1, TILE(i + 1)); } }
    XPH(buf);
    if (i + 1 < NT) { if (!late) VMWAIT(3); else VMWAIT(2); } else VMWAIT(0);
    __syncthreads();
    if (!late) { if (i + 1 < NT) { VDMA(buf ^ 1, TILE(i + 1)); } } else { if (i + 2 < NT) { KDMA(buf, TILE(i + 2)); } }
    YPH(buf);
    if (!late) { if (i + 1 < NT) VMWAIT(2); else VMWAIT(0); } else { if (i + 2 < NT) VMWAIT(3); else VMWAIT(0); }
    __syncthreads();
  }
  if (!late) __syncthreads();
#undef XPH
#undef YPH
#undef TILE
  if (hi == 0) li_l[r32] = l_reg; asm volatile("s_waitcnt lgkmcnt(0)" ::: "memory");
  float rli[16];
#pragma unroll
  for (int r = 0; r < 16; ++r) rli[r] = __builtin_amdgcn_rcpf(li_l[crow(r, hi)]);
  char* ow = lds + wid * 8192;
  {
    const int r32e = opaque(r32);
    const bool odd = r32e & 1;
#pragma unroll
    for (int r = 0; r < 16; r += 2) {
      const int orow = crow(r, hi) + (odd ? 1 : 0);
#pragma unroll
      for (int d0 = 0; d0 < 4; ++d0) {
        const float a = o[d0][r] * rli[r], b = o[d0][r + 1] * rli[r + 1];
        const float x = __shfl_xor(odd ? a : b, 1);
        const unsigned w = odd ? pack2(x, b) : pack2(a, x);
        const int col = d0 * 32 + (r32e & ~1);
        *(unsigned*)(ow + orow * 256 + ((((col >> 3) ^ orow) & 15) << 4) + ((col & 7) << 1)) = w;
      }
    }
  }
  asm volatile("s_waitcnt lgkmcnt(0)" ::: "memory");
  {
    const int le = opaque(lane), chunk = le & 15, rsub = le >> 4;
    bf16_t* Ow = Ob + (size_t)(wid * QBLK) * 1024 + chunk * 8; const bf16_t* Gw = Gb + (size_t)(wid * QBLK) * AW + chunk * 8; float* Sw = Sb + (size_t)(wid * QBLK) * 4;
    u32x4 gv[8];
#pragma unroll
    for (int i = 0; i < 8; ++i) gv[i] = *(const u32x4*)(Gw + (size_t)(4 * i + rsub) * AW);
#pragma unroll
    for (int i = 0; i < 8; ++i) {
      const int row = 4 * i + rsub;
      const u32x4 ov = *(const u32x4*)(ow + row * 256 + (((chunk ^ row) & 15) << 4));
      float s = 0.f; u32x4 wv;
#pragma unroll
      for (int e = 0; e < 4; ++e) {
        const float o0 = __uint_as_float(ov[e] << 16), o1 = __uint_as_float(ov[e] & 0xffff0000u);
        s += o0 * o0 + o1 * o1;
        wv[e] = pack2(o0 * __uint_as_float(gv[i][e] << 16), o1 * __uint_as_float(gv[i][e] & 0xffff0000u));
      }
      *(u32x4*)(Ow + (size_t)row * 1024) = wv;
      s += __shfl_xor(s, 1); s += __shfl_xor(s, 2); s += __shfl_xor(s, 4); s += __shfl_xor(s, 8);
      if (chunk == 0) Sw[row * 4] = s;
    }
  }
  __syncthreads();
#undef KDMA
#undef VDMA
#undef VMWAIT
#undef RESC
}
}

__device__ __forceinline__ void attn_unit(const Params& p, int u, char* lds) {
  const int qb = u & 7, bh = u >> 3;
  const bf16_t* Q = (const bf16_t*)(p.ws + WS_Q); const bf16_t* Kf = (const bf16_t*)(p.ws + WS_K); const bf16_t* V = (const bf16_t*)(p.ws + WS_V); bf16_t* amix = (bf16_t*)(p.ws + WS_AMIX); const bf16_t* gat = (const bf16_t*)(p.ws + WS_GAT); float* ssa = (float*)(p.ws + WS_SSA);
  const int b = bh >> 2, h = bh & 3;
  att::unit(Q + ((size_t)bh * SEQ + qb * 256) * DQK, Kf + (size_t)bh * SEQ * DQK, V + (size_t)bh * SEQ * DV, amix + ((size_t)b * SEQ + qb * 256) * 1024 + h * DV, gat + ((size_t)b * SEQ + qb * 256) * AW + h * DV, ssa + ((size_t)b * SEQ + qb * 256) * 4 + h, lds, ATT_ROT * qb);
}
__device__ void s5_unit(const Params& p, int unit, char* lds, char* scr) {
  GemmRegs G;
  const int g = unit & 31, j = unit >> 5;
  const int tid = threadIdx.x, lane = tid & 63, w = tid >> 6, wm = w >> 2, wn = w & 3;
  const bf16_t* U = (const bf16_t*)(p.ws + WS_US) + ((size_t)g * NTOK + (size_t)j * 4096) * 16;
  bf16_t* carry = (bf16_t*)scr;
  f32x16 acc[2][4];
  const bf16_t* mq = (const bf16_t*)(p.ws + WS_S5MQ) + (size_t)g * 131072;
  gemm256(U, 256, 16, 64, 4, U, 256, 16, 64, 0, (const bf16_t*)(p.ws + WS_S5P) + (size_t)g * 65536, 256, 64, lds, acc, G, false);
  {
    const int lane_o = opaque(lane), l31 = lane_o & 31, hi = lane_o >> 5;
#pragma unroll
    for (int mt = 0; mt < 4; ++mt) {
      const int r = 128 * wm + 32 * mt + l31;
#pragma unroll
      for (int nt = 0; nt < 2; ++nt)
#pragma unroll
        for (int q = 0; q < 4; ++q)
          tile_put(lds, r, 64 * wn + 32 * nt + 8 * q + 4 * hi, pack2(acc[nt][mt][4 * q], acc[nt][mt][4 * q + 1]), pack2(acc[nt][mt][4 * q + 2], acc[nt][mt][4 * q + 3]));
      __builtin_amdgcn_sched_barrier(0);
    }
  }
  gemm_preload(GNext{U, 256, 16, 64, mq, 512, 64, 0, 8}, G);
  __syncthreads();
  if (tid < 256) {
    const int bb = tid >> 7, idx = tid & 127, dir = idx >> 6, n = 2 * idx;
    const f32x2 lt = ((const f32x2*)(p.ws + WS_S5LT))[g * 128 + idx];
    float hr = 0.f, hi_ = 0.f;
#pragma unroll 8
    for (int cc = 0; cc < 128; ++cc) {
      const int c = dir ? 127 - cc : cc, r = bb * 128 + c;
      const unsigned sv = *(const unsigned*)(lds + r * 512 + ((((n >> 3) ^ r) & 31) << 4) + ((n & 7) << 1));
      *(unsigned*)(carry + (size_t)r * 256 + n) = pack2(hr, hi_);
      const float sr = __uint_as_float(sv << 16), si = __uint_as_float(sv & 0xffff0000u);
      const float nr = lt[0] * hr - lt[1] * hi_ + sr, ni = lt[0] * hi_ + lt[1] * hr + si;
      hr = nr; hi_ = ni;
    }
  }
  __syncthreads();
  gemm256(U, 256, 16, 64, 4, carry, 256, 16, 64, 4, mq, 512, 64, lds, acc, G, true);
  {
    const int lane_o = opaque(lane), l31 = lane_o & 31, hi = lane_o >> 5;
#pragma unroll
    for (int mt = 0; mt < 4; ++mt) {
      const int r = 128 * wm + 32 * mt + l31;
#pragma unroll
      for (int nt = 0; nt < 2; ++nt)
#pragma unroll
        for (int q = 0; q < 4; ++q) {
          const int n = 64 * wn + 32 * nt + 8 * q + 4 * hi;
          const u32x2 uv = *(const u32x2*)(U + (size_t)r * 256 + n);
          const f32x4 dv = *(const f32x4*)(p.s5d + g * 16 + (n & 15));
          const float u[4] = {__uint_as_float(uv[0] << 16), __uint_as_float(uv[0] & 0xffff0000u), __uint_as_float(uv[1] << 16), __uint_as_float(uv[1] & 0xffff0000u)};
          float y[4];
#pragma unroll
          for (int e = 0; e < 4; ++e) y[e] = gelu_tanh_f(acc[nt][mt][4 * q + e] + dv[e] * u[e]);
          tile_put(lds, r, n, pack2(y[0], y[1]), pack2(y[2], y[3]));
        }
      __builtin_amdgcn_sched_barrier(0);
    }
  }
  __syncthreads();
  tile_out(lds, (bf16_t*)(p.ws + WS_YS) + ((size_t)g * NTOK + (size_t)j * 4096) * 16 + (opaque(tid) & 31) * 8, 256, 1, 0);
  __syncthreads();
}
namespace cg = cooperative_groups;
#ifndef REP_P0
#define REP_P0 1
#endif
#ifndef REP_P1
#define REP_P1 1
#endif
#ifndef REP_P1B
#define REP_P1B 1
#endif
#ifndef REP_S5
#define REP_S5 1
#endif
#ifndef REP_AT
#define REP_AT 1
#endif
#ifndef REP_P3
#define REP_P3 1
#endif

constexpr int LDS_BYTES = GEMM_LDS + 16384;

__global__ __launch_bounds__(512, 1) void hymba_megakernel(Params p) {
  extern __shared__ __attribute__((aligned(16))) char lds[];
  cg::grid_group grid = cg::this_grid();
  const int nblk = gridDim.x, bid = blockIdx.x;
  for (int rep = 0; rep < REP_P0; ++rep) { prep_phase(p, bid, nblk, (float*)lds); }
  grid.sync();
  for (int rep = 0; rep < REP_P1; ++rep) {
    const bool g256 = (nblk == 256);
    const int x = bid & 7, c = bid >> 3, mrow = c >> 3, nc0 = c & 7;
    const int iters = g256 ? 8 : 8 * ((NTOK / 256 - bid + nblk - 1) / nblk);
#pragma unroll 1
    for (int it = 0; it < iters; ++it) {
      const int nt = g256 ? ((nc0 + it) & 7) : (it & 7), mt_ = g256 ? 32 * x + 4 * it + mrow : bid + (it >> 3) * nblk;
      const int up = g256 ? (nt < 2 ? nt + 1 : 0) : (nt == 7 ? 3 : 0);
      phase1_win(p, mt_, nt, lds, 0);
      if (up) phase1_up(p, mt_, up, lds, g256);
    }
  }
  grid.sync();
  {
    const int x = bid & 7, c = bid >> 3;
    char* scr = p.ws + WS_SCR + (size_t)bid * 393216;
    const bool g256 = (nblk == 256);
    const int n5 = g256 ? 2 : (512 - bid + nblk - 1) / nblk, na = g256 ? 4 : (NB * NH * 8 - bid + nblk - 1) / nblk;
    const bool s5first = ((bid >> 6) & 1) == 0;
    if (s5first) {
    for (int rep = 0; rep < REP_S5; ++rep)
#pragma unroll 1
      for (int r = 0; r < n5; ++r) s5_unit(p, g256 ? (4 * x + (c & 3)) + 32 * ((c >> 2) + 8 * r) : bid + r * nblk, lds, scr);
    }
    for (int rep = 0; rep < REP_AT; ++rep)
#pragma unroll 1
      for (int r = 0; r < na; ++r) attn_unit(p, g256 ? ((((4 * x + (3 - r)) * 4 + (c >> 3))) << 3) + (c & 7) : bid + r * nblk, lds);
    if (!s5first) {
    for (int rep = 0; rep < REP_S5; ++rep)
#pragma unroll 1
      for (int r = 0; r < n5; ++r) s5_unit(p, g256 ? (4 * x + (c & 3)) + 32 * ((c >> 2) + 8 * r) : bid + r * nblk, lds, scr);
    }
  }
  grid.sync();
  for (int rep = 0; rep < REP_P3; ++rep) for (int t = bid; t < NTOK / 256; t += nblk) phase3_tile(p, (nblk == 256) ? 32 * (bid & 7) + (bid >> 3) : t, lds);
}

static Params make_params(void* const* d_in, void* d_out, void* d_ws) {
  Params p{};
  p.x = (const float*)d_in[0]; p.pos = (const int*)d_in[1]; p.pre_g = (const float*)d_in[2]; p.w_in = (const float*)d_in[3]; p.q_g = (const float*)d_in[4];
  p.w_uq = (const float*)d_in[5]; p.kv_g = (const float*)d_in[6]; p.w_ukv = (const float*)d_in[7]; p.ao_g = (const float*)d_in[8]; p.lam_re = (const float*)d_in[9];
  p.lam_im = (const float*)d_in[10]; p.log_dt = (const float*)d_in[11]; p.b_re = (const float*)d_in[12]; p.b_im = (const float*)d_in[13]; p.c_re = (const float*)d_in[14];
  p.c_im = (const float*)d_in[15]; p.s5d = (const float*)d_in[16]; p.w_glu = (const float*)d_in[17]; p.b_glu = (const float*)d_in[18]; p.so_g = (const float*)d_in[19];
  p.w_out = (const float*)d_in[20]; p.post_g = (const float*)d_in[21]; p.out = (float*)d_out; p.ws = (char*)d_ws;
  return p;
}

extern "C" void kernel_launch(void* const* d_in, const int* in_sizes, int n_in, void* d_out, int out_size, void* d_ws, size_t ws_size, hipStream_t stream) {
  if (n_in != 22 || in_sizes[0] != NTOK * DM || out_size != NTOK * DM || ws_size < WS_END) {
    fprintf(stderr, "kernel_launch: shape mismatch n_in %d in0 %d out %d ws %zu (need %zu)\n", n_in, n_in > 0 ? in_sizes[0] : -1, out_size, ws_size, (size_t)WS_END);
    return;
  }
  static int grid_blocks = 0;
  if (!grid_blocks) {
    if (hipFuncSetAttribute((const void*)hymba_megakernel, hipFuncAttributeMaxDynamicSharedMemorySize, LDS_BYTES) != hipSuccess) { fprintf(stderr, "kernel_launch: LDS attribute failed\n"); return; }
    int dev = 0, cus = 0, per_cu = 0;
    (void)hipGetDevice(&dev);
    (void)hipDeviceGetAttribute(&cus, hipDeviceAttributeMultiprocessorCount, dev);
    (void)hipOccupancyMaxActiveBlocksPerMultiprocessor(&per_cu, hymba_megakernel, 512, LDS_BYTES);
    if (per_cu < 1 || cus < 1) { fprintf(stderr, "kernel_launch: occupancy query gave %d blocks/CU on %d CUs\n", per_cu, cus); return; }
    grid_blocks = cus;
  }
  Params p = make_params(d_in, d_out, d_ws);
  void* args[] = {&p};
  hipError_t e = hipLaunchCooperativeKernel((void*)hymba_megakernel, dim3(grid_blocks), dim3(512), args, LDS_BYTES, stream);
  if (e != hipSuccess) fprintf(stderr, "cooperative launch failed: %s (grid %d)\n", hipGetErrorString(e), grid_blocks);
}
```

Measured before the change: 1.403 ms.

## Use per-XCD group barriers, 32x32 MFMA GEMM, XCD-local data placement and tiled aliasing

Replaces two of the grid-wide syncs with per-XCD counter barriers in the 256-block configuration, and remaps work so each XCD's phases touch only its own tokens. The main GEMM moves from 16x16x32 to 32x32x16 MFMA with a new swizzle. Workspace is re-aliased into per-tile slices, and the x-conversion writes wider 16-byte stores via lane shuffles. Attention reorders the QK and DMA issue and changes the priority and barrier cadence. These target grid-sync cost, LDS read traffic and cache locality, at the risk of subtle aliasing or barrier races.

New measurement: 1.323 ms. -5.7%, faster.

```diff
diff --git a/kernel.hip b/kernel.hip
--- a/kernel.hip
+++ b/kernel.hip
@@ -39,8 +39,7 @@
 constexpr size_t WS_S5P = WS_WOUT + (size_t)1024 * 1024 * 2;
 constexpr size_t WS_S5MQ = WS_S5P + (size_t)32 * 256 * 256 * 2;
 constexpr size_t WS_S5LT = WS_S5MQ + (size_t)32 * 256 * 512 * 2;
-constexpr size_t WS_ROPE = al256(WS_S5LT + (size_t)32 * 2 * 64 * 2 * 4);
-constexpr size_t WS_RSX = WS_ROPE + (size_t)NTOK * 64 * 4;
+constexpr size_t WS_RSX = al256(WS_S5LT + (size_t)32 * 2 * 64 * 2 * 4);
 constexpr size_t WS_RSQ = WS_RSX + (size_t)NTOK * 4;
 constexpr size_t WS_RSKV = WS_RSQ + (size_t)NTOK * 4;
 constexpr size_t WS_GAT = WS_RSKV + (size_t)NTOK * 4;
@@ -50,7 +49,8 @@
 constexpr size_t WS_K = WS_Q + (size_t)NTOK * NH * DQK * 2;
 constexpr size_t WS_V = WS_K + (size_t)NTOK * NH * DQK * 2;
 constexpr size_t WS_XB = WS_V + (size_t)NTOK * NH * DV * 2;
-constexpr size_t WS_ZQ = WS_XB + (size_t)NTOK * DM * 2;
+constexpr size_t WS_ROPE = WS_XB + (size_t)NTOK * DM * 2;
+constexpr size_t WS_ZQ = WS_ROPE + (size_t)NTOK * 64 * 4;
 constexpr size_t WS_ZKV = WS_ZQ + (size_t)NTOK * 256 * 2;
 constexpr size_t WS_O = WS_ZKV + (size_t)NTOK * 128 * 2;
 constexpr size_t WS_YS = WS_O + (size_t)NTOK * 512 * 2;
@@ -58,10 +58,23 @@
 constexpr size_t WS_BAR = WS_SCR + (size_t)256 * 393216;
 constexpr size_t WS_SSA = WS_BAR + 4096;
 constexpr size_t WS_END = WS_SSA + (size_t)NTOK * 16;
-constexpr size_t WS_AMIX = WS_XB;
+constexpr size_t WS_AMIX = WS_ROPE;
 constexpr size_t WS_MIXED = WS_Q;
 static_assert(WS_END <= (size_t)1024 * 1024 * 1024, "workspace exceeds 1 GiB");
 static_assert((size_t)NTOK * 1024 * 4 <= WS_XB - WS_Q, "mixed alias too large");
+static_assert((size_t)NTOK * 1024 * 2 <= WS_YS - WS_ROPE, "amix alias too large");
+
+__device__ __forceinline__ bf16_t* amix_tile(char* ws, int t) {
+  const int x = t >> 5, k = t & 31;
+  const size_t off = k < 4 ? WS_ROPE + (size_t)x * 2097152 + (size_t)k * 524288 : k < 12 ? WS_ZQ + (size_t)x * 4194304 + (size_t)(k - 4) * 524288
+                   : k < 16 ? WS_ZKV + (size_t)x * 2097152 + (size_t)(k - 12) * 524288 : WS_O + (size_t)x * 8388608 + (size_t)(k - 16) * 524288;
+  return (bf16_t*)(ws + off);
+}
+__device__ __forceinline__ bf16_t* mixed_tile(char* ws, int t) {
+  const int b = t >> 3, k = t & 7;
+  return (bf16_t*)(ws + (k < 6 ? WS_Q + (size_t)b * 3145728 + (size_t)k * 524288 : WS_K + (size_t)b * 3145728 + (size_t)(k - 6) * 524288));
+}
+static_assert((size_t)NTOK / 8 * 64 * 4 == 2097152 && (size_t)NTOK / 8 * 256 * 2 == 4194304 && (size_t)NTOK / 8 * 512 * 2 == 8388608 && (size_t)NH * SEQ * DQK * 2 == 3145728, "tile alias slices");
 
 struct Params {
   const float* x; const int* pos; const float* pre_g; const float* w_in; const float* q_g; const float* w_uq; const float* kv_g; const float* w_ukv;
@@ -69,6 +82,7 @@
   const float* s5d; const float* w_glu; const float* b_glu; const float* so_g; const float* w_out; const float* post_g;
   float* out; char* ws;
 };
+
 __device__ __forceinline__ void transpose_tile(const float* __restrict__ src, int Nsrc, const float* __restrict__ g0, const float* __restrict__ g1, int gsplit,
                                                bf16_t* __restrict__ dst, int K, int n0, int k0, float* tile, bool tiled = false) {
   const int tid = threadIdx.x;
@@ -86,7 +100,7 @@
   __syncthreads();
 }
 
-__device__ void prep_xconv(const Params& p, int slot0, int myslots, int nslot);
+__device__ void prep_xconv(const Params& p, int slot0, int myslots, int nslot, int xcd);
 __device__ void prep_s5_group(const Params& p, int g, int half, char* lds);
 __device__ void prep_phase(const Params& p, int bid, int nblk, float* tile) {
   char* ws = p.ws;
@@ -124,7 +138,8 @@
           const float r = (float)(a - k * 6.283185307179586); *(f32x2*)(rope + i * 2) = (f32x2){cosf(r), sinf(r)}; } }
     }
   }
-  prep_xconv(p, wb, 1, nwb);
+  if (nblk == 256) prep_xconv(p, (bid >> 3) - 8, 1, 24, bid & 7);
+  else prep_xconv(p, wb, 1, nwb, -1);
 }
 
 __device__ void prep_s5_group(const Params& p, int g, int half, char* lds) {
@@ -197,7 +212,7 @@
   __syncthreads();
 }
 
-__device__ void prep_xconv(const Params& p, int slot0, int myslots, int nslot) {
+__device__ void prep_xconv(const Params& p, int slot0, int myslots, int nslot, int xcd) {
   char* ws = p.ws;
   const int tid = opaque(threadIdx.x);
 
@@ -206,8 +221,9 @@
 #pragma unroll 1
     for (int sl = 0; sl < myslots; ++sl)
 #pragma unroll 1
-    for (int v0 = ((slot0 + sl) * 8 + w) * 4; v0 < NTOK; v0 += nslot * 8 * 4) {
-      const int tv = v0 >> 8, itv = tv >> 5, rest = tv & 31, r0 = ((32 * (rest >> 2) + 4 * (7 - itv) + (rest & 3)) << 8) + (v0 & 255);
+    for (int v0 = ((slot0 + sl) * 8 + w) * 4; v0 < (xcd >= 0 ? NTOK / 8 : NTOK); v0 += nslot * 8 * 4) {
+      const int tv = v0 >> 8, itv = tv >> 5, rest = tv & 31;
+      const int r0 = xcd >= 0 ? ((32 * xcd + 4 * (7 - (tv >> 2)) + (tv & 3)) << 8) + (v0 & 255) : ((32 * (rest >> 2) + 4 * (7 - itv) + (rest & 3)) << 8) + (v0 & 255);
       f32x4 v[4][4];
 #pragma unroll
       for (int u = 0; u < 4; ++u)
@@ -221,9 +237,18 @@
 #pragma unroll
         for (int o = 32; o > 0; o >>= 1) s += __shfl_xor(s, o);
         if (lane == 0) rsx[r0 + u] = rsqrtf(s * (1.f / DM) + EPS);
-#pragma unroll
-        for (int i = 0; i < 4; ++i) { const u32x2 o2 = {pack2(v[u][i][0], v[u][i][1]), pack2(v[u][i][2], v[u][i][3])}; const int row = r0 + u, col = i * 256 + lane * 4;
-          *(u32x2*)(xb + (size_t)((row >> 8) * 32 + (col >> 5)) * 8192 + (size_t)(row & 255) * 32 + (col & 31)) = o2; }
+      }
+#pragma unroll
+      for (int u = 0; u < 4; u += 2) {
+        const bool odd = lane & 1;
+#pragma unroll
+        for (int i = 0; i < 4; ++i) {
+          const unsigned a0 = pack2(v[u][i][0], v[u][i][1]), a1 = pack2(v[u][i][2], v[u][i][3]), b0 = pack2(v[u + 1][i][0], v[u + 1][i][1]), b1 = pack2(v[u + 1][i][2], v[u + 1][i][3]);
+          const unsigned r0x = __shfl_xor(odd ? a0 : b0, 1), r1x = __shfl_xor(odd ? a1 : b1, 1);
+          const u32x4 o4 = odd ? (u32x4){r0x, r1x, b0, b1} : (u32x4){a0, a1, r0x, r1x};
+          const int row = r0 + u + (odd ? 1 : 0), col = i * 256 + (lane & ~1) * 4;
+          *(u32x4*)(xb + (size_t)((row >> 8) * 32 + (col >> 5)) * 8192 + (size_t)(row & 255) * 32 + (col & 31)) = o4;
+        }
       }
     }
 }
@@ -283,20 +308,31 @@
   unsigned keep;
   asm volatile("s_mov_b32 %0, m0\n\ts_mov_b32 m0, %2\n\ts_nop 0\n\tglobal_load_lds_dwordx4 %1, off\n\ts_mov_b32 m0, %0" : "=&s"(keep) : "v"(gsrc), "s"(lds_dst) : "memory");
 }
-__device__ __forceinline__ int sw4(int b) { return (0x78 >> (2 * b)) & 3; }
 __device__ __forceinline__ void gemm256_dma(const bf16_t* __restrict__ A1, int lda1, size_t gs1, size_t ktsA1, int nk1, const bf16_t* __restrict__ A2, int lda2, size_t gs2, size_t ktsA2, int nk2,
-                                        const bf16_t* __restrict__ Bt, int ldb, size_t ktsB, char* lds, f32x4 (&acc)[4][8], int krot = 0, bool keep_acc = false, const float* resc = nullptr, size_t hsA = 32, size_t hsB = 32) {
-  const int tid = opaque(threadIdx.x), lane = tid & 63, w = __builtin_amdgcn_readfirstlane(tid >> 6), wm = w >> 2, wn = w & 3, l15 = lane & 15;
+                                        const bf16_t* __restrict__ Bt, int ldb, size_t ktsB, char* lds, f32x16 (&acc)[2][4], int krot = 0, bool keep_acc = false, const float* resc = nullptr, size_t hsA = 32, size_t hsB = 32) {
+  const int tid = opaque(threadIdx.x), lane = tid & 63, w = __builtin_amdgcn_readfirstlane(tid >> 6), wm = w >> 2, wn = w & 3, l31 = lane & 31, hi = lane >> 5;
   const int nk = nk1 + nk2, ns = 2 * nk;
   if (!keep_acc) {
 #pragma unroll
-    for (int nt = 0; nt < 4; ++nt)
-#pragma unroll
-      for (int mt = 0; mt < 8; ++mt) acc[nt][mt] = (f32x4){0.f, 0.f, 0.f, 0.f};
+    for (int nt = 0; nt < 2; ++nt)
+#pragma unroll
+      for (int mt = 0; mt < 4; ++mt)
+#pragma unroll
+        for (int r = 0; r < 16; ++r) acc[nt][mt][r] = 0.f;
   }
   const int rb0 = 16 * w + (lane >> 2), rb1 = 16 * (w + 8) + (lane >> 2);
-  const int c0 = (lane & 3) ^ sw4((rb0 >> 2) & 3), c1 = (lane & 3) ^ sw4((rb1 >> 2) & 3);
+  const int c0 = (lane & 3) ^ ((rb0 >> 2) & 3), c1 = (lane & 3) ^ ((rb1 >> 2) & 3);
   const unsigned ldsb = (unsigned)(uintptr_t)lds;
+#define DMA_STEP(st_) do { const int st__ = (st_), t64 = st__ >> 1, hf = st__ & 1, kq = krot ? (resc ? ((t64 & (nk >> 1)) | ((t64 + krot) & ((nk >> 1) - 1))) : ((t64 + krot) & (nk - 1))) : t64; \
+    const bf16_t* Ap; int lda; size_t gs; if (kq < nk1) { Ap = A1 + (size_t)kq * ktsA1; lda = lda1; gs = gs1; } else { Ap = A2 + (size_t)(kq - nk1) * ktsA2; lda = lda2; gs = gs2; } \
+    const unsigned sb_ = ldsb + (st__ & 3) * 32768; \
+    dma16g(Ap + (size_t)rb0 * lda + (size_t)hf * hsA + (size_t)(c0 >> 1) * gs + (c0 & 1) * 8, __builtin_amdgcn_readfirstlane(sb_ + w * 1024)); \
+    dma16g(Ap + (size_t)rb1 * lda + (size_t)hf * hsA + (size_t)(c1 >> 1) * gs + (c1 & 1) * 8, __builtin_amdgcn_readfirstlane(sb_ + (w + 8) * 1024)); \
+    const bf16_t* Bp = Bt + (size_t)kq * ktsB + hf * hsB; \
+    dma16g(Bp + (size_t)rb0 * ldb + c0 * 8, __builtin_amdgcn_readfirstlane(sb_ + 16384 + w * 1024)); \
+    dma16g(Bp + (size_t)rb1 * ldb + c1 * 8, __builtin_amdgcn_readfirstlane(sb_ + 16384 + (w + 8) * 1024)); } while (0)
+  const int xoff = (128 * wm + l31) * 64, woff = 16384 + (64 * wn + l31) * 64, swz = (l31 >> 2) & 3;
+  DMA_STEP(0); DMA_STEP(1); DMA_STEP(2);
 #define DMA_SETUP(st_) const int st3_ = (st_), t64_ = st3_ >> 1, hf_ = st3_ & 1, kq_ = krot ? (resc ? ((t64_ & (nk >> 1)) | ((t64_ + krot) & ((nk >> 1) - 1))) : ((t64_ + krot) & (nk - 1))) : t64_; \
     const bf16_t* Ap_; int lda_; size_t gs_; if (kq_ < nk1) { Ap_ = A1 + (size_t)kq_ * ktsA1; lda_ = lda1; gs_ = gs1; } else { Ap_ = A2 + (size_t)(kq_ - nk1) * ktsA2; lda_ = lda2; gs_ = gs2; } \
     const unsigned sb3_ = ldsb + (st3_ & 3) * 32768; const bf16_t* Bp_ = Bt + (size_t)kq_ * ktsB + hf_ * hsB;
@@ -305,9 +341,7 @@
     if ((q) == 1) dma16g(Ap_ + (size_t)rb1 * lda_ + (size_t)hf_ * hsA + (size_t)(c1 >> 1) * gs_ + (c1 & 1) * 8, __builtin_amdgcn_readfirstlane(sb3_ + (w + 8) * 1024)); \
     if ((q) == 2) dma16g(Bp_ + (size_t)rb0 * ldb + c0 * 8, __builtin_amdgcn_readfirstlane(sb3_ + 16384 + w * 1024)); \
     if ((q) == 3) dma16g(Bp_ + (size_t)rb1 * ldb + c1 * 8, __builtin_amdgcn_readfirstlane(sb3_ + 16384 + (w + 8) * 1024)); } } while (0)
-  const int co = (((lane >> 4) ^ sw4(l15 >> 2)) << 4), xoff = (128 * wm + l15) * 64 + co, woff = 16384 + (64 * wn + l15) * 64 + co;
-  { const bool more = true; { DMA_SETUP(0) DMA_PIECE(0); DMA_PIECE(1); DMA_PIECE(2); DMA_PIECE(3); } { DMA_SETUP(1) DMA_PIECE(0); DMA_PIECE(1); DMA_PIECE(2); DMA_PIECE(3); } { DMA_SETUP(2) DMA_PIECE(0); DMA_PIECE(1); DMA_PIECE(2); DMA_PIECE(3); } }
-#define MMA8(NT) do { _Pragma("unroll") for (int mt = 0; mt < 8; ++mt) acc[NT][mt] = __builtin_amdgcn_mfma_f32_16x16x32_bf16(wf[NT], xf[mt], acc[NT][mt], 0, 0, 0); } while (0)
+#define MMA4(WF, XF, NT) do { _Pragma("unroll") for (int mt = 0; mt < 4; ++mt) acc[NT][mt] = __builtin_amdgcn_mfma_f32_32x32x16_bf16(WF[NT], XF[mt], acc[NT][mt], 0, 0, 0); } while (0)
 #pragma unroll 1
   for (int st = 0; st < ns; ++st) {
     if (st + 2 < ns) asm volatile("s_waitcnt vmcnt(8)" ::: "memory"); else if (st + 1 < ns) asm volatile("s_waitcnt vmcnt(4)" ::: "memory"); else asm volatile("s_waitcnt vmcnt(0)" ::: "memory");
@@ -316,32 +350,37 @@
     DMA_SETUP(st + 3)
     if (resc && st == (ns >> 1)) {
 #pragma unroll
-      for (int nt = 0; nt < 4; ++nt)
-#pragma unroll
-        for (int mt = 0; mt < 8; ++mt)
-#pragma unroll
-          for (int r = 0; r < 4; ++r) acc[nt][mt][r] *= resc[mt];
+      for (int nt = 0; nt < 2; ++nt)
+#pragma unroll
+        for (int mt = 0; mt < 4; ++mt)
+#pragma unroll
+          for (int r = 0; r < 16; ++r) acc[nt][mt][r] *= resc[mt];
     }
     const char* sb = lds + (st & 3) * 32768;
-    bf16x8 xf[8], wf[4];
-    wf[0] = *(const bf16x8*)(sb + woff);
-#pragma unroll
-    for (int mt = 0; mt < 8; ++mt) xf[mt] = *(const bf16x8*)(sb + xoff + mt * 1024);
-#pragma unroll
-    for (int nt = 1; nt < 4; ++nt) wf[nt] = *(const bf16x8*)(sb + woff + nt * 1024);
-    MMA8(0);
+    const int coA = ((0 + hi) ^ swz) << 4, coB = ((2 + hi) ^ swz) << 4;
+    bf16x8 xf0[4], wf0[2], xf1[4], wf1[2];
+#pragma unroll
+    for (int mt = 0; mt < 4; ++mt) xf0[mt] = *(const bf16x8*)(sb + xoff + mt * 2048 + coA);
+#pragma unroll
+    for (int nt = 0; nt < 2; ++nt) wf0[nt] = *(const bf16x8*)(sb + woff + nt * 2048 + coA);
+    MMA4(wf0, xf0, 0);
     __builtin_amdgcn_sched_barrier(0); DMA_PIECE(0); __builtin_amdgcn_sched_barrier(0);
-    MMA8(1);
+#pragma unroll
+    for (int mt = 0; mt < 4; ++mt) xf1[mt] = *(const bf16x8*)(sb + xoff + mt * 2048 + coB);
+#pragma unroll
+    for (int nt = 0; nt < 2; ++nt) wf1[nt] = *(const bf16x8*)(sb + woff + nt * 2048 + coB);
+    MMA4(wf0, xf0, 1);
     __builtin_amdgcn_sched_barrier(0); DMA_PIECE(1); __builtin_amdgcn_sched_barrier(0);
-    MMA8(2);
+    MMA4(wf1, xf1, 0);
     __builtin_amdgcn_sched_barrier(0); DMA_PIECE(2); __builtin_amdgcn_sched_barrier(0);
-    MMA8(3);
+    MMA4(wf1, xf1, 1);
     __builtin_amdgcn_sched_barrier(0); DMA_PIECE(3); __builtin_amdgcn_sched_barrier(0);
     asm volatile("s_waitcnt lgkmcnt(0)" ::: "memory");
   }
 #undef DMA_SETUP
 #undef DMA_PIECE
-#undef MMA8
+#undef MMA4
+#undef DMA_STEP
   __syncthreads();
 }
 
@@ -398,62 +437,66 @@
   const float* rope = (const float*)(ws + WS_ROPE);
   { const int tp = opaque(tid); if (tp < 256) rsx[tp] = ((const float*)(ws + WS_RSX))[m0 + tp]; }
   __syncthreads();
-  f32x4 acc[4][8];
+  f32x16 acc[2][4];
   {
     const int n0 = ntile * 256;
     gemm256_dma(xb + (size_t)mtile * 16 * 16384, 32, 16, 16384, 16, xb, 32, 16, 16384, 0, (const bf16_t*)(ws + WS_WIN) + (size_t)ntile * 16 * 16384, 32, 16384, lds, acc, krot, false, nullptr, 8192, 8192);
     {
-      const int tid_o = opaque(threadIdx.x), lane_o = tid_o & 63, l15 = lane_o & 15, q4 = lane_o >> 4, w = tid_o >> 6, wm = w >> 2, wn = w & 3;
+      const int tid_o = opaque(threadIdx.x), lane_o = tid_o & 63, l31 = lane_o & 31, hi = lane_o >> 5, w = tid_o >> 6, wm = w >> 2, wn = w & 3;
       const int cb = n0 + 64 * wn;
       if (cb == C_ZKR) {
 #pragma unroll
-        for (int mt = 0; mt < 8; ++mt) {
-          const int rl = 128 * wm + 16 * mt + l15;
+        for (int mt = 0; mt < 4; ++mt) {
+          const int rl = 128 * wm + 32 * mt + l31;
           const float rs = rsx[rl];
-          const float* rp = rope + ((size_t)(m0 + rl) * 32 + 4 * q4) * 2;
-#pragma unroll
-          for (int nt = 0; nt < 2; ++nt) {
-            const f32x4 t0 = *(const f32x4*)(rp + 32 * nt), t1 = *(const f32x4*)(rp + 32 * nt + 4);
+          const float* rp = rope + ((size_t)(m0 + rl) * 32 + 4 * hi) * 2;
+#pragma unroll
+          for (int q = 0; q < 4; ++q) {
+            const f32x4 t0 = *(const f32x4*)(rp + 16 * q), t1 = *(const f32x4*)(rp + 16 * q + 4);
             const float cs[4] = {t0[0], t0[2], t1[0], t1[2]}, sn[4] = {t0[1], t0[3], t1[1], t1[3]};
             float o1[4], o2[4];
 #pragma unroll
-            for (int e = 0; e < 4; ++e) { const float a = acc[nt][mt][e] * rs, bb = acc[nt + 2][mt][e] * rs; o1[e] = a * cs[e] - bb * sn[e]; o2[e] = a * sn[e] + bb * cs[e]; }
-            tile_put(lds, rl, 64 * wn + 16 * nt + 4 * q4, pack2(o1[0], o1[1]), pack2(o1[2], o1[3]));
-            tile_put(lds, rl, 64 * wn + 32 + 16 * nt + 4 * q4, pack2(o2[0], o2[1]), pack2(o2[2], o2[3]));
+            for (int e = 0; e < 4; ++e) { const float a = acc[0][mt][4 * q + e] * rs, bb = acc[1][mt][4 * q + e] * rs; o1[e] = a * cs[e] - bb * sn[e]; o2[e] = a * sn[e] + bb * cs[e]; }
+            tile_put(lds, rl, 64 * wn + 8 * q + 4 * hi, pack2(o1[0], o1[1]), pack2(o1[2], o1[3]));
+            tile_put(lds, rl, 64 * wn + 32 + 8 * q + 4 * hi, pack2(o2[0], o2[1]), pack2(o2[2], o2[3]));
           }
-          if (mt & 1) __builtin_amdgcn_sched_barrier(0);
+          __builtin_amdgcn_sched_barrier(0);
         }
       } else if (cb < C_ZKR) {
 #pragma unroll
-        for (int mt = 0; mt < 8; ++mt) {
-          const int rl = 128 * wm + 16 * mt + l15;
+        for (int mt = 0; mt < 4; ++mt) {
+          const int rl = 128 * wm + 32 * mt + l31;
           const float rs = rsx[rl];
           float sq = 0.f;
 #pragma unroll
-          for (int nt = 0; nt < 4; ++nt) {
-            float v[4];
-#pragma unroll
-            for (int e = 0; e < 4; ++e) { v[e] = acc[nt][mt][e] * rs; sq += v[e] * v[e]; }
-            tile_put(lds, rl, 64 * wn + 16 * nt + 4 * q4, pack2(v[0], v[1]), pack2(v[2], v[3]));
-          }
-          sq += __shfl_xor(sq, 16); sq += __shfl_xor(sq, 32);
-          if (q4 == 0) { if (cb < C_ZKV) ssq[wn * 256 + rl] = sq; else sskv[wn * 256 + rl] = sq; }
-          if (mt & 1) __builtin_amdgcn_sched_barrier(0);
+          for (int nt = 0; nt < 2; ++nt)
+#pragma unroll
+            for (int q = 0; q < 4; ++q) {
+              float v[4];
+#pragma unroll
+              for (int e = 0; e < 4; ++e) { v[e] = acc[nt][mt][4 * q + e] * rs; sq += v[e] * v[e]; }
+              tile_put(lds, rl, 64 * wn + 32 * nt + 8 * q + 4 * hi, pack2(v[0], v[1]), pack2(v[2], v[3]));
+            }
+          sq += __shfl_xor(sq, 32);
+          if (hi == 0) { if (cb < C_ZKV) ssq[wn * 256 + rl] = sq; else sskv[wn * 256 + rl] = sq; }
+          __builtin_amdgcn_sched_barrier(0);
         }
       } else if (cb < DIN) {
         const bool gate = !(cb >= C_US && cb < C_GS);
 #pragma unroll
-        for (int mt = 0; mt < 8; ++mt) {
-          const int rl = 128 * wm + 16 * mt + l15;
+        for (int mt = 0; mt < 4; ++mt) {
+          const int rl = 128 * wm + 32 * mt + l31;
           const float rs = rsx[rl];
 #pragma unroll
-          for (int nt = 0; nt < 4; ++nt) {
-            float v[4];
-#pragma unroll
-            for (int e = 0; e < 4; ++e) { v[e] = acc[nt][mt][e] * rs; if (gate) v[e] = silu_f(v[e]); }
-            tile_put(lds, rl, 64 * wn + 16 * nt + 4 * q4, pack2(v[0], v[1]), pack2(v[2], v[3]));
-          }
-          if (mt & 1) __builtin_amdgcn_sched_barrier(0);
+          for (int nt = 0; nt < 2; ++nt)
+#pragma unroll
+            for (int q = 0; q < 4; ++q) {
+              float v[4];
+#pragma unroll
+              for (int e = 0; e < 4; ++e) { v[e] = acc[nt][mt][4 * q + e] * rs; if (gate) v[e] = silu_f(v[e]); }
+              tile_put(lds, rl, 64 * wn + 32 * nt + 8 * q + 4 * hi, pack2(v[0], v[1]), pack2(v[2], v[3]));
+            }
+          __builtin_amdgcn_sched_barrier(0);
         }
       }
     }
@@ -466,7 +509,7 @@
       else if (col < C_GA) { base = Kf + (((size_t)bat * NH) * SEQ + s0) * DQK + 128 + (col - C_ZKR); ld = DQK; nrep = 4; }
       else if (col < C_US) { base = gat + (size_t)m0 * 512 + (col - C_GA); ld = 512; }
       else if (col < C_GS) { const int cc = col - C_US; base = us + ((size_t)(cc >> 4) * NTOK + m0) * 16 + (cc & 15); ld = 16; }
-      else if (col < DIN) { base = gss + (size_t)m0 * 512 + (col - C_GS); ld = 512; }
+      else if (col < DIN) { const int cc = col - C_GS; base = gss + ((size_t)(cc >> 4) * NTOK + m0) * 16 + (cc & 15); ld = 16; }
       if (base) tile_out(lds, base, ld, nrep, (size_t)SEQ * DQK, (col >= C_GA && col < C_US) || col >= C_GS);
     }
     __syncthreads();
@@ -591,9 +634,8 @@
   float* ssa = (float*)(lds + L3_SSA); float* sss = (float*)(lds + L3_SSS); float* ssm = (float*)(lds + L3_SSM);
   const bf16_t* ys = (const bf16_t*)(ws + WS_YS);
   const bf16_t* gat = (const bf16_t*)(ws + WS_GAT); const bf16_t* gss = (const bf16_t*)(ws + WS_GSS);
-  bf16_t* amix = (bf16_t*)(ws + WS_AMIX); bf16_t* mixed = (bf16_t*)(ws + WS_MIXED);
+  bf16_t* amix = amix_tile(ws, mtile); bf16_t* mixed = mixed_tile(ws, mtile);
   f32x16 acc[2][4];
-  f32x4 acc4[4][8];
 #pragma unroll 1
   for (int ntile = 0; ntile < 2; ++ntile) {
     const int n0 = ntile * 256;
@@ -618,7 +660,7 @@
             const u32x2 yv = *(const u32x2*)(ys + ((size_t)(col >> 4) * NTOK + row) * 16 + (col & 15));
             const float y[4] = {__uint_as_float(yv[0] << 16), __uint_as_float(yv[0] & 0xffff0000u), __uint_as_float(yv[1] << 16), __uint_as_float(yv[1] & 0xffff0000u)};
             float v[4];
-            const u32x2 gv = *(const u32x2*)(gss + (size_t)row * 512 + col);
+            const u32x2 gv = *(const u32x2*)(gss + ((size_t)(col >> 4) * NTOK + row) * 16 + (col & 15));
             const float gg[4] = {__uint_as_float(gv[0] << 16), __uint_as_float(gv[0] & 0xffff0000u), __uint_as_float(gv[1] << 16), __uint_as_float(gv[1] & 0xffff0000u)};
 #pragma unroll
             for (int e = 0; e < 4; ++e) { v[e] = y[e] * sigmoid_f(acc[nt][mt][4 * q + e] + bg[e]); sq += v[e] * v[e]; v[e] *= gg[e]; }
@@ -631,19 +673,19 @@
     }
     gemm_preload(nxg, G);
     __syncthreads();
-    tile_out(lds, amix + (size_t)m0 * 1024 + 512 + n0 + (opaque(tid) & 31) * 8, 1024, 1, 0);
+    tile_out(lds, amix + 512 + n0 + (opaque(tid) & 31) * 8, 1024, 1, 0);
     __syncthreads();
   }
   __syncthreads();
 #pragma unroll 1
   for (int ntile = 0; ntile < 4; ++ntile) {
     const int n0 = ntile * 256;
-    float resc[8];
+    float resc[4];
     {
-      const int lane_r = opaque(lane), l15r = lane_r & 15;
-#pragma unroll
-      for (int mt = 0; mt < 8; ++mt) {
-        const int rl = 128 * wm + 16 * mt + l15r;
+      const int lane_r = opaque(lane), l31r = lane_r & 31;
+#pragma unroll
+      for (int mt = 0; mt < 4; ++mt) {
+        const int rl = 128 * wm + 32 * mt + l31r;
         const f32x4 sa = *(const f32x4*)((const float*)(ws + WS_SSA) + (size_t)(m0 + rl) * 4);
         const float ra = rsqrtf((sa[0] + sa[1] + sa[2] + sa[3]) * (1.f / 512.f) + EPS);
         resc[mt] = ra / rsqrtf((sss[rl] + sss[256 + rl] + sss[512 + rl] + sss[768 + rl]) * (1.f / 512.f) + EPS);
@@ -651,45 +693,47 @@
     }
     const bf16_t* wout = (const bf16_t*)(ws + WS_WOUT);
     const int rot3 = P3_ROT ? ((blockIdx.x >> 3) & 7) : 0;
-    gemm256_dma(amix + (size_t)m0 * 1024, 1024, 16, 64, 16, amix, 1024, 16, 64, 0, wout + (size_t)n0 * 1024, 1024, 64, lds, acc4, rot3, false, resc);
+    gemm256_dma(amix, 1024, 16, 64, 16, amix, 1024, 16, 64, 0, wout + (size_t)n0 * 1024, 1024, 64, lds, acc, rot3, false, resc);
     {
-      const int lane_o = opaque(lane), l15 = lane_o & 15, q4 = lane_o >> 4;
-#pragma unroll
-      for (int mt = 0; mt < 8; ++mt) {
-        const int rl = 128 * wm + 16 * mt + l15;
+      const int lane_o = opaque(lane), l31 = lane_o & 31, hi = lane_o >> 5;
+#pragma unroll
+      for (int mt = 0; mt < 4; ++mt) {
+        const int rl = 128 * wm + 32 * mt + l31;
         const float rsv = rsqrtf((sss[rl] + sss[256 + rl] + sss[512 + rl] + sss[768 + rl]) * (1.f / 512.f) + EPS);
         float sq = 0.f;
 #pragma unroll
-        for (int nt = 0; nt < 4; ++nt) {
-          float v[4];
-#pragma unroll
-          for (int e = 0; e < 4; ++e) { v[e] = acc4[nt][mt][e] * rsv; sq += v[e] * v[e]; }
-          tile_put(lds, rl, 64 * wn + 16 * nt + 4 * q4, pack2(v[0], v[1]), pack2(v[2], v[3]));
-        }
-        sq += __shfl_xor(sq, 16); sq += __shfl_xor(sq, 32);
-        if (q4 == 0) { if (ntile == 0) ssm[wn * 256 + rl] = sq; else ssm[wn * 256 + rl] += sq; }
-        if (mt & 1) __builtin_amdgcn_sched_barrier(0);
+        for (int nt = 0; nt < 2; ++nt)
+#pragma unroll
+          for (int q = 0; q < 4; ++q) {
+            float v[4];
+#pragma unroll
+            for (int e = 0; e < 4; ++e) { v[e] = acc[nt][mt][4 * q + e] * rsv; sq += v[e] * v[e]; }
+            tile_put(lds, rl, 64 * wn + 32 * nt + 8 * q + 4 * hi, pack2(v[0], v[1]), pack2(v[2], v[3]));
+          }
+        sq += __shfl_xor(sq, 32);
+        if (hi == 0) { if (ntile == 0) ssm[wn * 256 + rl] = sq; else ssm[wn * 256 + rl] += sq; }
+        __builtin_amdgcn_sched_barrier(0);
       }
     }
     __syncthreads();
-    tile_out(lds, mixed + (size_t)m0 * 1024 + n0 + (opaque(tid) & 31) * 8, 1024, 1, 0);
-    __syncthreads();
+    if (ntile < 3) { tile_out(lds, mixed + n0 + (opaque(tid) & 31) * 8, 1024, 1, 0); __syncthreads(); }
   }
   {
+    const bf16_t* xb = (const bf16_t*)(ws + WS_XB);
     const int tid_o = opaque(tid), c8 = (tid_o & 127) * 8;
     const f32x4 g0 = *(const f32x4*)(p.post_g + c8), g1 = *(const f32x4*)(p.post_g + c8 + 4);
 #pragma unroll 1
     for (int r0 = tid_o >> 7; r0 < 256; r0 += 16) {
-      bf16x8 mv[4]; f32x4 xa[4], xc[4];
-#pragma unroll
-      for (int u2 = 0; u2 < 4; ++u2) { const size_t row = m0 + r0 + 4 * u2; mv[u2] = *(const bf16x8*)(mixed + row * 1024 + c8); xa[u2] = __builtin_nontemporal_load((const f32x4*)(p.x + row * DM + c8)); xc[u2] = __builtin_nontemporal_load((const f32x4*)(p.x + row * DM + c8 + 4)); }
+      bf16x8 mv[4], xv[4];
+#pragma unroll
+      for (int u2 = 0; u2 < 4; ++u2) { const size_t row = m0 + r0 + 4 * u2; if (c8 < 768) mv[u2] = *(const bf16x8*)(mixed + (size_t)(r0 + 4 * u2) * 1024 + c8); else { const u32x4 t = tile_get(lds, r0 + 4 * u2, (c8 - 768) >> 3); mv[u2] = *(const bf16x8*)&t; } xv[u2] = __builtin_nontemporal_load((const bf16x8*)(xb + ((size_t)(mtile * 32 + (c8 >> 5)) * 256 + r0 + 4 * u2) * 32 + (c8 & 31))); }
 #pragma unroll
       for (int u2 = 0; u2 < 4; ++u2) {
         const int rl = r0 + 4 * u2;
         const float rs = rsqrtf((ssm[rl] + ssm[256 + rl] + ssm[512 + rl] + ssm[768 + rl]) * (1.f / DM) + EPS);
         f32x4 oa, oc;
 #pragma unroll
-        for (int e = 0; e < 4; ++e) { oa[e] = xa[u2][e] + bf2f((bf16_t)mv[u2][e]) * rs * g0[e]; oc[e] = xc[u2][e] + bf2f((bf16_t)mv[u2][4 + e]) * rs * g1[e]; }
+        for (int e = 0; e < 4; ++e) { oa[e] = bf2f((bf16_t)xv[u2][e]) + bf2f((bf16_t)mv[u2][e]) * rs * g0[e]; oc[e] = bf2f((bf16_t)xv[u2][4 + e]) + bf2f((bf16_t)mv[u2][4 + e]) * rs * g1[e]; }
         __builtin_nontemporal_store(oa, (f32x4*)(p.out + (size_t)(m0 + rl) * DM + c8)); __builtin_nontemporal_store(oc, (f32x4*)(p.out + (size_t)(m0 + rl) * DM + c8 + 4));
       }
     }
@@ -762,7 +806,7 @@
     const bf16x8 b1 = *reinterpret_cast<const bf16x8*>(k1p + off);
     p0 = __builtin_amdgcn_mfma_f32_32x32x16_bf16(b0, qr[d0], p0, 0, 0, 0);
     p1 = __builtin_amdgcn_mfma_f32_32x32x16_bf16(b1, qr[d0], p1, 0, 0, 0);
-    if ((d0 & 3) == 3) SBAR(); }
+    if ((d0 & 1) == 1) SBAR(); }
 }
 __device__ __forceinline__ int v_st(int k, int c) { const int kk = (k & ~0xC) | ((k & 4) << 1) | ((k & 8) >> 1); return ((kk >> 3) * 4 + (c >> 5)) * 512 + ((kk & 7) * 32 + (c & 31)) * 2; }
 __device__ __forceinline__ int v_rd_base(int lane) { return ((lane & 3) << 3) | (((lane >> 2) & 3) << 6) | (((lane >> 4) & 1) << 5) | (((lane >> 5) & 1) << 8); }
@@ -797,8 +841,6 @@
   const bf16_t* Qw = Qb + (size_t)(wid * QBLK + r32) * DQK + hi * 8;
 #pragma unroll
   for (int d0 = 0; d0 < 12; ++d0) qr[d0] = *reinterpret_cast<const bf16x8*>(Qw + d0 * 16);
-#pragma unroll
-  for (int d0 = 0; d0 < 12; ++d0) asm volatile("" : "+v"(qr[d0]));
   unsigned ksrc[3], vsrc[2];
 #pragma unroll
   for (int i = 0; i < 3; ++i) { const int s = (i * 8 + wid) * 64 + lane, row = s / 24, cp = s - row * 24, c = (cp & ~7) | ((cp & 7) ^ ((row >> 1) & 7)); ksrc[i] = row * DQK + c * 8; }
@@ -814,16 +856,21 @@
     _Pragma("unroll") for (int d = 0; d < 4; ++d) _Pragma("unroll") for (int r = 0; r < 16; ++r) o[d][r] *= al_l[crow(r, hi)]; } } while (0)
   f32x16 p0, p1; float mn, al; bf16x8 pa0, pa1, pa2, pa3; constexpr int NT = SEQ / KVBLK;
   const bool late = (ATT_LATE) && wid >= 4;
-#define XPH(b) do { SBAR(); __builtin_amdgcn_s_setprio(1); qkt(p0, p1, K_lds + (b) * SHM_K, qr, r32, hi); __builtin_amdgcn_s_setprio(0); partialSM(p0, p1, m_reg, mn, al); SBAR(); } while (0)
-#define YPH(b) do { SBAR(); RESC(al); finishSM(p0, p1, al, l_reg, pa0, pa1, pa2, pa3); SBAR(); __builtin_amdgcn_s_setprio(1); pv_d0(o, vb0 + (b) * SHM_V, pa0, pa1, pa2, pa3); __builtin_amdgcn_s_setprio(0); SBAR(); } while (0)
+#define XPH_A(b) do { SBAR(); __builtin_amdgcn_s_setprio(1); qkt(p0, p1, K_lds + (b) * SHM_K, qr, r32, hi); __builtin_amdgcn_s_setprio(0); SBAR(); } while (0)
+#define XPH_B() do { partialSM(p0, p1, m_reg, mn, al); SBAR(); } while (0)
+#define YPH(b) do { SBAR(); RESC(al); finishSM(p0, p1, al, l_reg, pa0, pa1, pa2, pa3); SBAR(); __builtin_amdgcn_s_setprio(2); pv_d0(o, vb0 + (b) * SHM_V, pa0, pa1, pa2, pa3); __builtin_amdgcn_s_setprio(0); SBAR(); } while (0)
 #define TILE(t) ((((t) + j0) & (NT - 1)) * KVBLK)
-  KDMA(0, TILE(0)); VDMA(0, TILE(0)); VMWAIT(0); __syncthreads();
+  KDMA(0, TILE(0)); VDMA(0, TILE(0));
+#pragma unroll
+  for (int d0 = 0; d0 < 12; ++d0) asm volatile("" : "+v"(qr[d0]));
+  VMWAIT(0); __syncthreads();
   if (late) { KDMA(1, TILE(1)); VMWAIT(3); __syncthreads(); }
 #pragma unroll 1
   for (int i = 0; i < NT; ++i) {
     const int buf = i & 1;
+    XPH_A(buf);
     if (!late) { if (i + 1 < NT) { KDMA(buf ^ 1, TILE(i + 1)); } } else { if (i + 1 < NT) { VDMA(buf ^ 1, TILE(i + 1)); } }
-    XPH(buf);
+    XPH_B();
     if (i + 1 < NT) { if (!late) VMWAIT(3); else VMWAIT(2); } else VMWAIT(0);
     __syncthreads();
     if (!late) { if (i + 1 < NT) { VDMA(buf ^ 1, TILE(i + 1)); } } else { if (i + 2 < NT) { KDMA(buf, TILE(i + 2)); } }
@@ -832,7 +879,8 @@
     __syncthreads();
   }
   if (!late) __syncthreads();
-#undef XPH
+#undef XPH_A
+#undef XPH_B
 #undef YPH
 #undef TILE
   if (hi == 0) li_l[r32] = l_reg; asm volatile("s_waitcnt lgkmcnt(0)" ::: "memory");
@@ -889,9 +937,9 @@
 
 __device__ __forceinline__ void attn_unit(const Params& p, int u, char* lds) {
   const int qb = u & 7, bh = u >> 3;
-  const bf16_t* Q = (const bf16_t*)(p.ws + WS_Q); const bf16_t* Kf = (const bf16_t*)(p.ws + WS_K); const bf16_t* V = (const bf16_t*)(p.ws + WS_V); bf16_t* amix = (bf16_t*)(p.ws + WS_AMIX); const bf16_t* gat = (const bf16_t*)(p.ws + WS_GAT); float* ssa = (float*)(p.ws + WS_SSA);
+  const bf16_t* Q = (const bf16_t*)(p.ws + WS_Q); const bf16_t* Kf = (const bf16_t*)(p.ws + WS_K); const bf16_t* V = (const bf16_t*)(p.ws + WS_V); const bf16_t* gat = (const bf16_t*)(p.ws + WS_GAT); float* ssa = (float*)(p.ws + WS_SSA);
   const int b = bh >> 2, h = bh & 3;
-  att::unit(Q + ((size_t)bh * SEQ + qb * 256) * DQK, Kf + (size_t)bh * SEQ * DQK, V + (size_t)bh * SEQ * DV, amix + ((size_t)b * SEQ + qb * 256) * 1024 + h * DV, gat + ((size_t)b * SEQ + qb * 256) * AW + h * DV, ssa + ((size_t)b * SEQ + qb * 256) * 4 + h, lds, ATT_ROT * qb);
+  att::unit(Q + ((size_t)bh * SEQ + qb * 256) * DQK, Kf + (size_t)bh * SEQ * DQK, V + (size_t)bh * SEQ * DV, amix_tile(p.ws, b * 8 + qb) + h * DV, gat + ((size_t)b * SEQ + qb * 256) * AW + h * DV, ssa + ((size_t)b * SEQ + qb * 256) * 4 + h, lds, ATT_ROT * qb);
 }
 __device__ void s5_unit(const Params& p, int unit, char* lds, char* scr) {
   GemmRegs G;
@@ -959,46 +1007,44 @@
   __syncthreads();
 }
 namespace cg = cooperative_groups;
-#ifndef REP_P0
-#define REP_P0 1
-#endif
-#ifndef REP_P1
-#define REP_P1 1
-#endif
-#ifndef REP_P1B
-#define REP_P1B 1
-#endif
-#ifndef REP_S5
-#define REP_S5 1
-#endif
-#ifndef REP_AT
-#define REP_AT 1
-#endif
-#ifndef REP_P3
-#define REP_P3 1
-#endif
 
 constexpr int LDS_BYTES = GEMM_LDS + 16384;
+
+__device__ __forceinline__ void group_barrier(unsigned* cnt, unsigned target) {
+  asm volatile("s_waitcnt vmcnt(0)" ::: "memory");
+  __syncthreads();
+  if (threadIdx.x == 0) {
+    __builtin_amdgcn_fence(__ATOMIC_RELEASE, "agent");
+    __hip_atomic_fetch_add(cnt, 1u, __ATOMIC_RELAXED, __HIP_MEMORY_SCOPE_AGENT);
+    while (__hip_atomic_load(cnt, __ATOMIC_RELAXED, __HIP_MEMORY_SCOPE_AGENT) < target) __builtin_amdgcn_s_sleep(4);
+    __builtin_amdgcn_fence(__ATOMIC_ACQUIRE, "agent");
+  }
+  __syncthreads();
+}
 
 __global__ __launch_bounds__(512, 1) void hymba_megakernel(Params p) {
   extern __shared__ __attribute__((aligned(16))) char lds[];
   cg::grid_group grid = cg::this_grid();
   const int nblk = gridDim.x, bid = blockIdx.x;
-  for (int rep = 0; rep < REP_P0; ++rep) { prep_phase(p, bid, nblk, (float*)lds); }
+  const bool xloc = (nblk == 256);
+  unsigned* gcnt = (unsigned*)(p.ws + WS_BAR) + (bid & 7) * 64;
+  if (bid == 0 && threadIdx.x < 8) ((unsigned*)(p.ws + WS_BAR))[threadIdx.x * 64] = 0u;
+  prep_phase(p, bid, nblk, (float*)lds);
   grid.sync();
-  for (int rep = 0; rep < REP_P1; ++rep) {
+  {
     const bool g256 = (nblk == 256);
     const int x = bid & 7, c = bid >> 3, mrow = c >> 3, nc0 = c & 7;
     const int iters = g256 ? 8 : 8 * ((NTOK / 256 - bid + nblk - 1) / nblk);
 #pragma unroll 1
     for (int it = 0; it < iters; ++it) {
-      const int nt = g256 ? ((nc0 + it) & 7) : (it & 7), mt_ = g256 ? 32 * x + 4 * it + mrow : bid + (it >> 3) * nblk;
+      const int j8 = (nc0 + it) & 7;
+      const int nt = g256 ? (((j8 & 3) << 1) | (j8 >> 2)) : (it & 7), mt_ = g256 ? 32 * x + 4 * it + mrow : bid + (it >> 3) * nblk;
       const int up = g256 ? (nt < 2 ? nt + 1 : 0) : (nt == 7 ? 3 : 0);
       phase1_win(p, mt_, nt, lds, 0);
       if (up) phase1_up(p, mt_, up, lds, g256);
     }
   }
-  grid.sync();
+  if (xloc) group_barrier(gcnt, 32u); else grid.sync();
   {
     const int x = bid & 7, c = bid >> 3;
     char* scr = p.ws + WS_SCR + (size_t)bid * 393216;
@@ -1006,21 +1052,18 @@
     const int n5 = g256 ? 2 : (512 - bid + nblk - 1) / nblk, na = g256 ? 4 : (NB * NH * 8 - bid + nblk - 1) / nblk;
     const bool s5first = ((bid >> 6) & 1) == 0;
     if (s5first) {
-    for (int rep = 0; rep < REP_S5; ++rep)
-#pragma unroll 1
-      for (int r = 0; r < n5; ++r) s5_unit(p, g256 ? (4 * x + (c & 3)) + 32 * ((c >> 2) + 8 * r) : bid + r * nblk, lds, scr);
-    }
-    for (int rep = 0; rep < REP_AT; ++rep)
+#pragma unroll 1
+      for (int r = 0; r < n5; ++r) s5_unit(p, g256 ? c + 32 * (2 * x + r) : bid + r * nblk, lds, scr);
+    }
 #pragma unroll 1
       for (int r = 0; r < na; ++r) attn_unit(p, g256 ? ((((4 * x + (3 - r)) * 4 + (c >> 3))) << 3) + (c & 7) : bid + r * nblk, lds);
     if (!s5first) {
-    for (int rep = 0; rep < REP_S5; ++rep)
-#pragma unroll 1
-      for (int r = 0; r < n5; ++r) s5_unit(p, g256 ? (4 * x + (c & 3)) + 32 * ((c >> 2) + 8 * r) : bid + r * nblk, lds, scr);
-    }
-  }
-  grid.sync();
-  for (int rep = 0; rep < REP_P3; ++rep) for (int t = bid; t < NTOK / 256; t += nblk) phase3_tile(p, (nblk == 256) ? 32 * (bid & 7) + (bid >> 3) : t, lds);
+#pragma unroll 1
+      for (int r = 0; r < n5; ++r) s5_unit(p, g256 ? c + 32 * (2 * x + r) : bid + r * nblk, lds, scr);
+    }
+  }
+  if (xloc) group_barrier(gcnt, 64u); else grid.sync();
+  for (int t = bid; t < NTOK / 256; t += nblk) phase3_tile(p, (nblk == 256) ? 32 * (bid & 7) + (bid >> 3) : t, lds);
 }
 
 static Params make_params(void* const* d_in, void* d_out, void* d_ws) {
```
